# Kernel tuning notes

Measured on AMD Instinct MI355X. Metric: run time of the kernel, lower is better.

Reference implementation:

```python
"""Hybrid autoregressive decoder trunk: 4 layers, YOCO-style dual path.

Layers 1..DEPTH//2 (path A) mix tokens with an S5 diagonal complex state-space layer.
The residual stream after the last A layer (after its second macaron FFN) is
compressed once into a multi-head-latent-attention latent, a decoupled rotary key and
the up-projected per-head keys/values. Every later layer (path B) attends causally to
that single shared K/V with its own query-side projections (DeepSeek-V3 style MLA).
Every layer: macaron half-step SwiGLU FFN -> [token mixer || 4-head memory
cross-attention] behind one combined input projection and one output projection ->
macaron half-step SwiGLU FFN, each sub-layer wrapped in sandwich RMSNorm.

Inputs:  x (BATCH, SEQ, D_MODEL) f32, mem (BATCH, 256, D_MODEL) f32,
         positions (BATCH, SEQ) int32, plus parameters.
Output:  (BATCH, SEQ, D_MODEL).
"""
import math
import jax, jax.numpy as jnp
from jax import lax

D_MODEL = 2048
BATCH = 4
SEQ = 4096
DEPTH = 4

N_A_LAYERS = DEPTH // 2
N_B_LAYERS = DEPTH - N_A_LAYERS
MIX_WIDTH = D_MODEL
N_MEM = 256
MEM_HEADS = 4
MEM_HEAD_DIM = 128
MEM_WIDTH = MEM_HEADS * MEM_HEAD_DIM
TOK_WIDTH = MIX_WIDTH - MEM_WIDTH
S5_GROUP = 16
S5_GROUPS = TOK_WIDTH // S5_GROUP
S5_STATE = 64
S5_DT_MIN = 1e-3
S5_DT_MAX = 1e-1
MLA_NOPE = 128
MLA_ROPE = 64
MLA_V = 128
MLA_HEADS = TOK_WIDTH // MLA_V
MLA_Q_RANK = 512
MLA_KV_RANK = 512
ROPE_THETA = 10000.0
D_FF = 5632
Q_BLOCK = 128
EPS = 1e-6


def rmsnorm(x, g):
    xf = x.astype(jnp.float32)
    y = xf * lax.rsqrt(jnp.mean(xf * xf, axis=-1, keepdims=True) + EPS)
    return (y * g.astype(jnp.float32)).astype(x.dtype)


def swiglu(h, w_gate, w_up, w_down):
    return (jax.nn.silu(h @ w_gate) * (h @ w_up)) @ w_down


def rope_tables(positions):
    inv_freq = ROPE_THETA ** (-jnp.arange(0, MLA_ROPE, 2, dtype=jnp.float32) / MLA_ROPE)
    ang = positions.astype(jnp.float32)[..., None] * inv_freq
    return jnp.cos(ang), jnp.sin(ang)


def apply_rope(t, cos, sin):
    half = t.shape[-1] // 2
    tf = t.astype(jnp.float32)
    t1, t2 = tf[..., :half], tf[..., half:]
    return jnp.concatenate([t1 * cos - t2 * sin, t1 * sin + t2 * cos], axis=-1).astype(t.dtype)


def s5_mix(u, lam_re, lam_im, b_re, b_im, c_re, c_im, d, log_dt, w_glu, b_glu):
    """S5 MIMO diagonal SSM per channel group, ZOH, associative scan, then GLU.
    u (B, S, TOK_WIDTH) -> (B, S, TOK_WIDTH)."""
    bsz, seq, _ = u.shape
    f32 = jnp.float32
    uf = u.astype(f32).reshape(bsz, seq, S5_GROUPS, S5_GROUP)
    lam = lax.complex(lam_re.astype(f32), lam_im.astype(f32))
    dt = jnp.exp(log_dt.astype(f32))[:, None]
    lam_bar = jnp.exp(lam * dt)
    b = lax.complex(b_re.astype(f32), b_im.astype(f32))
    b_bar = ((lam_bar - 1.0) / lam)[..., None] * b
    bu = jnp.einsum('gpc,bsgc->bsgp', b_bar, uf.astype(jnp.complex64))
    a = jnp.broadcast_to(lam_bar, bu.shape)

    def combine(left, right):
        a_l, b_l = left
        a_r, b_r = right
        return a_r * a_l, a_r * b_l + b_r

    _, states = lax.associative_scan(combine, (a, bu), axis=1)
    c = lax.complex(c_re.astype(f32), c_im.astype(f32))
    y = jnp.real(jnp.einsum('gcp,bsgp->bsgc', c, states)) + d.astype(f32).reshape(S5_GROUPS, S5_GROUP) * uf
    y = jax.nn.gelu(y.reshape(bsz, seq, TOK_WIDTH))
    y = y * jax.nn.sigmoid(y @ w_glu.astype(f32) + b_glu.astype(f32))
    return y.astype(u.dtype)


def shared_latent_kv(x, kv_in_norm, w_dkv, kv_norm, w_uk, w_uv, w_kr, cos, sin):
    """Compressed KV latent + decoupled rotary key, computed once for all B layers."""
    bsz, seq, _ = x.shape
    h = rmsnorm(x, kv_in_norm)
    c_kv = rmsnorm(h @ w_dkv, kv_norm)
    k_nope = (c_kv @ w_uk).reshape(bsz, seq, MLA_HEADS, MLA_NOPE)
    v = (c_kv @ w_uv).reshape(bsz, seq, MLA_HEADS, MLA_V)
    k_rope = apply_rope(h @ w_kr, cos, sin)
    return k_nope, k_rope, v


def mla_attend(q_nope, q_rope, k_nope, k_rope, v):
    """Causal MLA attention swept in 128-query blocks over the key prefix."""
    bsz, seq = q_nope.shape[0], q_nope.shape[1]
    scale = (MLA_NOPE + MLA_ROPE) ** -0.5
    outs = []
    for start in range(0, seq, Q_BLOCK):
        end = start + Q_BLOCK
        s = (jnp.einsum('bqhd,bkhd->bhqk', q_nope[:, start:end], k_nope[:, :end])
             + jnp.einsum('bqhr,bkr->bhqk', q_rope[:, start:end], k_rope[:, :end]))
        s = s.astype(jnp.float32) * scale
        qi = jnp.arange(start, end)[:, None]
        ki = jnp.arange(end)[None, :]
        s = jnp.where(ki <= qi, s, -jnp.inf)
        p = jax.nn.softmax(s, axis=-1).astype(v.dtype)
        outs.append(jnp.einsum('bhqk,bkhd->bqhd', p, v[:, :end]))
    o = jnp.concatenate(outs, axis=1)
    return o.reshape(bsz, seq, MLA_HEADS * MLA_V)


def mem_attend(q, mem_k, mem_v):
    """q (B, S, MEM_WIDTH); mem_k/mem_v (B, N_MEM, H, hd). Full attention over memory tokens."""
    bsz, seq, _ = q.shape
    qh = q.reshape(bsz, seq, MEM_HEADS, MEM_HEAD_DIM)
    s = jnp.einsum('bqhd,bkhd->bhqk', qh, mem_k).astype(jnp.float32) * (MEM_HEAD_DIM ** -0.5)
    p = jax.nn.softmax(s, axis=-1).astype(mem_v.dtype)
    return jnp.einsum('bhqk,bkhd->bqhd', p, mem_v).reshape(bsz, seq, MEM_WIDTH)


def setup_inputs(seed: int = 0) -> dict:
    key = jax.random.key(seed)
    ks = iter(jax.random.split(key, 40))
    f32 = jnp.float32

    def nrm(shape, fan_in):
        return jax.random.normal(next(ks), shape, f32) * (fan_in ** -0.5)

    def gain(shape):
        return 1.0 + 0.02 * jax.random.normal(next(ks), shape, f32)

    x = jax.random.normal(next(ks), (BATCH, SEQ, D_MODEL), f32)
    mem = jax.random.normal(next(ks), (BATCH, N_MEM, D_MODEL), f32)
    offset = jax.random.randint(next(ks), (BATCH, 1), 0, 1024, dtype=jnp.int32)
    positions = offset + jnp.arange(SEQ, dtype=jnp.int32)[None, :]

    n_idx = jnp.arange(S5_STATE, dtype=f32)[None, None, :]
    lam_re = -0.5 + 0.01 * jax.random.normal(next(ks), (N_A_LAYERS, S5_GROUPS, S5_STATE), f32)
    lam_im = math.pi * n_idx + 0.01 * jax.random.normal(next(ks), (N_A_LAYERS, S5_GROUPS, S5_STATE), f32)
    log_dt = jax.random.uniform(next(ks), (N_A_LAYERS, S5_GROUPS), f32,
                                math.log(S5_DT_MIN), math.log(S5_DT_MAX))

    return {
        'x': x,
        'mem': mem,
        'positions': positions,
        'norms': gain((DEPTH, 6, D_MODEL)),
        'ffn_w_gate': nrm((DEPTH, 2, D_MODEL, D_FF), D_MODEL),
        'ffn_w_up': nrm((DEPTH, 2, D_MODEL, D_FF), D_MODEL),
        'ffn_w_down': nrm((DEPTH, 2, D_FF, D_MODEL), D_FF),
        'w_out': nrm((DEPTH, MIX_WIDTH, D_MODEL), MIX_WIDTH),
        'mem_norm': gain((DEPTH, D_MODEL)),
        'mem_w_kv': nrm((DEPTH, D_MODEL, 2 * MEM_WIDTH), D_MODEL),
        'a_w_in': nrm((N_A_LAYERS, D_MODEL, TOK_WIDTH + MEM_WIDTH), D_MODEL),
        's5_lambda_re': lam_re,
        's5_lambda_im': lam_im,
        's5_b_re': nrm((N_A_LAYERS, S5_GROUPS, S5_STATE, S5_GROUP), 2 * S5_GROUP),
        's5_b_im': nrm((N_A_LAYERS, S5_GROUPS, S5_STATE, S5_GROUP), 2 * S5_GROUP),
        's5_c_re': nrm((N_A_LAYERS, S5_GROUPS, S5_GROUP, S5_STATE), 2 * S5_STATE),
        's5_c_im': nrm((N_A_LAYERS, S5_GROUPS, S5_GROUP, S5_STATE), 2 * S5_STATE),
        's5_d': jax.random.normal(next(ks), (N_A_LAYERS, TOK_WIDTH), f32),
        's5_log_dt': log_dt,
        's5_w_glu': nrm((N_A_LAYERS, TOK_WIDTH, TOK_WIDTH), TOK_WIDTH),
        's5_b_glu': 0.01 * jax.random.normal(next(ks), (N_A_LAYERS, TOK_WIDTH), f32),
        'b_w_in': nrm((N_B_LAYERS, D_MODEL, MLA_Q_RANK + MEM_WIDTH), D_MODEL),
        'mla_q_norm': gain((N_B_LAYERS, MLA_Q_RANK)),
        'mla_w_uq': nrm((N_B_LAYERS, MLA_Q_RANK, MLA_HEADS * (MLA_NOPE + MLA_ROPE)), MLA_Q_RANK),
        'kv_in_norm': gain((D_MODEL,)),
        'w_dkv': nrm((D_MODEL, MLA_KV_RANK), D_MODEL),
        'kv_norm': gain((MLA_KV_RANK,)),
        'w_uk': nrm((MLA_KV_RANK, MLA_HEADS * MLA_NOPE), MLA_KV_RANK),
        'w_uv': nrm((MLA_KV_RANK, MLA_HEADS * MLA_V), MLA_KV_RANK),
        'w_kr': nrm((D_MODEL, MLA_ROPE), D_MODEL),
    }


def reference(x, mem, positions, norms, ffn_w_gate, ffn_w_up, ffn_w_down, w_out,
              mem_norm, mem_w_kv, a_w_in, s5_lambda_re, s5_lambda_im, s5_b_re, s5_b_im,
              s5_c_re, s5_c_im, s5_d, s5_log_dt, s5_w_glu, s5_b_glu, b_w_in, mla_q_norm,
              mla_w_uq, kv_in_norm, w_dkv, kv_norm, w_uk, w_uv, w_kr):
    bsz, seq, _ = x.shape
    n_mem = mem.shape[1]
    cos, sin = rope_tables(positions)
    cos_h, sin_h = cos[:, :, None, :], sin[:, :, None, :]
    k_nope = k_rope = v_shared = None

    for l in range(DEPTH):
        if l == N_A_LAYERS:
            k_nope, k_rope, v_shared = shared_latent_kv(x, kv_in_norm, w_dkv, kv_norm,
                                                        w_uk, w_uv, w_kr, cos, sin)
        g = norms[l]
        h = rmsnorm(x, g[0])
        x = x + 0.5 * rmsnorm(swiglu(h, ffn_w_gate[l, 0], ffn_w_up[l, 0], ffn_w_down[l, 0]), g[1])

        mkv = rmsnorm(mem, mem_norm[l]) @ mem_w_kv[l]
        mem_k = mkv[..., :MEM_WIDTH].reshape(bsz, n_mem, MEM_HEADS, MEM_HEAD_DIM)
        mem_v = mkv[..., MEM_WIDTH:].reshape(bsz, n_mem, MEM_HEADS, MEM_HEAD_DIM)

        h = rmsnorm(x, g[2])
        if l < N_A_LAYERS:
            z = h @ a_w_in[l]
            tok = s5_mix(z[..., :TOK_WIDTH], s5_lambda_re[l], s5_lambda_im[l], s5_b_re[l],
                         s5_b_im[l], s5_c_re[l], s5_c_im[l], s5_d[l], s5_log_dt[l],
                         s5_w_glu[l], s5_b_glu[l])
            q_mem = z[..., TOK_WIDTH:]
        else:
            j = l - N_A_LAYERS
            z = h @ b_w_in[j]
            c_q = rmsnorm(z[..., :MLA_Q_RANK], mla_q_norm[j])
            q = (c_q @ mla_w_uq[j]).reshape(bsz, seq, MLA_HEADS, MLA_NOPE + MLA_ROPE)
            q_nope = q[..., :MLA_NOPE]
            q_rope = apply_rope(q[..., MLA_NOPE:], cos_h, sin_h)
            tok = mla_attend(q_nope, q_rope, k_nope, k_rope, v_shared)
            q_mem = z[..., MLA_Q_RANK:]
        mem_o = mem_attend(q_mem, mem_k, mem_v)
        o = jnp.concatenate([tok, mem_o], axis=-1) @ w_out[l]
        x = x + rmsnorm(o, g[3])

        h = rmsnorm(x, g[4])
        x = x + 0.5 * rmsnorm(swiglu(h, ffn_w_gate[l, 1], ffn_w_up[l, 1], ffn_w_down[l, 1]), g[5])
    return x
```

## Files before the change

kernel.hip:

```cpp
#include <hip/hip_runtime.h>
#include <cstdio>
#include <cstdint>

#ifndef MK_PER_PHASE
#define MK_PER_PHASE 0
#endif

#ifndef EN_MASK
#define EN_MASK 0xFFFF
#endif
#define EN(b) ((EN_MASK >> (b)) & 1)
#ifndef REP_MASK
#define REP_MASK 0
#endif
#define REPG(b) ((REP_MASK >> (b)) & 1)
#ifndef NPASS
#define NPASS 1
#endif
constexpr int DM = 2048, BATCH = 4, SEQ = 4096, M = BATCH * SEQ, DEPTH = 4, NA = 2;
constexpr int NMEM = 256, MEMW = 512, TOKW = 1536, DFF = 5632;
constexpr int S5G = 96, S5P = 64, S5C = 16, S5T = 16, NCHUNK = M / S5T, CPB = SEQ / S5T;
constexpr int QRANK = 512, KVRANK = 512, NH = 12, DNOPE = 128, DROPE = 64, DQKH = 192, DVH = 128;
constexpr float EPS = 1e-6f;
constexpr int YGS = NCHUNK * 256;

#define GAS __attribute__((address_space(1)))
#define LAS __attribute__((address_space(3)))
typedef unsigned short bf16_t;
typedef short bf16x8 __attribute__((ext_vector_type(8)));
typedef short s16x4 __attribute__((ext_vector_type(4)));
typedef float f32x4 __attribute__((ext_vector_type(4)));
typedef float f32x2 __attribute__((ext_vector_type(2)));
typedef float f32x16 __attribute__((ext_vector_type(16)));
typedef unsigned u32x4 __attribute__((ext_vector_type(4)));
typedef unsigned u32x2 __attribute__((ext_vector_type(2)));

__device__ __forceinline__ unsigned cvt_pk_bf16(float lo, float hi) { unsigned r; asm volatile("v_cvt_pk_bf16_f32 %0, %1, %2" : "=v"(r) : "v"(lo), "v"(hi)); return r; }
__device__ __forceinline__ u32x4 pack8(f32x4 a, f32x4 b) { u32x4 w; w.x = cvt_pk_bf16(a[0], a[1]); w.y = cvt_pk_bf16(a[2], a[3]); w.z = cvt_pk_bf16(b[0], b[1]); w.w = cvt_pk_bf16(b[2], b[3]); return w; }
__device__ __forceinline__ float bf2f(unsigned short b) { return __uint_as_float(((unsigned)b) << 16); }
__device__ __forceinline__ void unpack8(u32x4 w, float* o) { o[0] = __uint_as_float(w.x << 16); o[1] = __uint_as_float(w.x & 0xffff0000u); o[2] = __uint_as_float(w.y << 16); o[3] = __uint_as_float(w.y & 0xffff0000u);
    o[4] = __uint_as_float(w.z << 16); o[5] = __uint_as_float(w.z & 0xffff0000u); o[6] = __uint_as_float(w.w << 16); o[7] = __uint_as_float(w.w & 0xffff0000u); }
__device__ __forceinline__ float fast_sigmoid(float v) { return __builtin_amdgcn_rcpf(1.0f + __builtin_amdgcn_exp2f(-1.4426950408889634f * v)); }
__device__ __forceinline__ float gelu_tanh(float v) { const float u = 0.7978845608028654f * (v + 0.044715f * v * v * v); const float t = 1.0f - 2.0f * __builtin_amdgcn_rcpf(__builtin_amdgcn_exp2f(2.885390081777927f * u) + 1.0f); return 0.5f * v * (1.0f + t); }

namespace pg8 {
constexpr int BM = 256, BK = 64, HALF = 128, HTB = HALF * BK * 2, STAGE_BYTES = 8 * HTB, NXCD = 8, WGM = 8;
__host__ __device__ __forceinline__ int lds_byte(int r, int c) { const int st = (r >> 4) * 2 + (c >> 5), rr = r & 15, cc = c & 31, ob = rr * 64 + cc * 2; return st * 1024 + (ob ^ (((ob >> 9) & 1) << 5)); }
__host__ __device__ __forceinline__ void stage_rc(int b, int& R, int& C) { const int st = b / 1024, sb = b % 1024, swz = sb ^ (((sb >> 9) & 1) << 5); R = (st >> 1) * 16 + swz / 64; C = (st & 1) * 32 + (swz % 64) / 2; }
__host__ __device__ __forceinline__ int perm32(int rho) { const int n = rho >> 4, i = rho & 15; return 8 * (i >> 2) + 4 * n + (i & 3); }

struct Unit { int pm, pn; };
struct Gemm { const bf16_t* A; const bf16_t* Bt; int K; int lda; int ldb; };

struct StaticOrder {
    int nM, nN, nwg, G, c;
    __device__ __forceinline__ void init(int nM_, int nN_, int G_, int c_) { nM = nM_; nN = nN_; nwg = nM * nN; G = G_; c = c_; }
    __device__ __forceinline__ bool next(int i, Unit& u) const {
        const long L = (long)i * G + c; if (L >= nwg) return false;
        int wgid = (int)L; { const int q = nwg / NXCD, r = nwg % NXCD, xcd = wgid % NXCD, off = wgid / NXCD; wgid = (xcd < r ? xcd * (q + 1) : r * (q + 1) + (xcd - r) * q) + off; }
        const int nig = WGM * nN, gid = wgid / nig, fm = gid * WGM, gsz = (nM - fm) < WGM ? (nM - fm) : WGM;
        u.pm = fm + ((wgid % nig) % gsz); u.pn = (wgid % nig) / gsz; return true;
    }
};
struct S5Order {
    int G, c;
    __device__ __forceinline__ bool next(int i, Unit& u) const { const int L = i * G + c; if (L >= S5G * 4) return false; u.pm = L; u.pn = L >> 2; return true; }
};
struct MemKvOrder {
    int G, c;
    __device__ __forceinline__ bool next(int i, Unit& u) const { const int L = i * G + c; if (L >= 64) return false; const int l = L >> 4, r = L & 15; u.pm = l * 4 + (r >> 2); u.pn = l * 4 + (r & 3); return true; }
};

struct EpiBf16 {
    static constexpr bool PERM = true;
    bf16_t* O; int ldc;
    __device__ __forceinline__ void operator()(const f32x4 (&acc)[2][2][4][2], const Unit& u, int wr, int wc, int fr, int fq) const {
        const int row0 = u.pm * BM + wr * 64 + fr, col0 = u.pn * BM + wc * 32 + 8 * fq;
#pragma unroll
        for (int ai = 0; ai < 2; ++ai)
#pragma unroll
            for (int m = 0; m < 4; ++m) { bf16_t* rowp = O + (size_t)(row0 + ai * HALF + m * 16) * ldc + col0;
#pragma unroll
                for (int bj = 0; bj < 2; ++bj) *(u32x4*)(rowp + bj * HALF) = pack8(acc[ai][bj][m][0], acc[ai][bj][m][1]); }
    }
};
struct EpiMemKv {
    static constexpr bool PERM = true;
    bf16_t* O;
    __device__ __forceinline__ void operator()(const f32x4 (&acc)[2][2][4][2], const Unit& u, int wr, int wc, int fr, int fq) const {
        const int row0 = u.pm * BM + wr * 64 + fr, col0 = (u.pn & 3) * BM + wc * 32 + 8 * fq;
#pragma unroll
        for (int ai = 0; ai < 2; ++ai)
#pragma unroll
            for (int m = 0; m < 4; ++m) { bf16_t* rowp = O + (size_t)(row0 + ai * HALF + m * 16) * 1024 + col0;
#pragma unroll
                for (int bj = 0; bj < 2; ++bj) *(u32x4*)(rowp + bj * HALF) = pack8(acc[ai][bj][m][0], acc[ai][bj][m][1]); }
    }
};
struct EpiSwiGLU {
    static constexpr bool PERM = true;
    bf16_t* O;
    __device__ __forceinline__ void operator()(const f32x4 (&acc)[2][2][4][2], const Unit& u, int wr, int wc, int fr, int fq) const {
        const int row0 = u.pm * BM + wr * 64 + fr, col0 = u.pn * HALF + wc * 32 + 8 * fq;
#pragma unroll
        for (int ai = 0; ai < 2; ++ai)
#pragma unroll
            for (int m = 0; m < 4; ++m) { bf16_t* rowp = O + (size_t)(row0 + ai * HALF + m * 16) * DFF + col0;
                f32x4 v0, v1;
#pragma unroll
                for (int j = 0; j < 4; ++j) { const float g0 = acc[ai][0][m][0][j], g1 = acc[ai][0][m][1][j]; v0[j] = g0 * fast_sigmoid(g0) * acc[ai][1][m][0][j]; v1[j] = g1 * fast_sigmoid(g1) * acc[ai][1][m][1][j]; }
                *(u32x4*)rowp = pack8(v0, v1); }
    }
};
struct EpiAin {
    static constexpr bool PERM = true;
    bf16_t* UH; bf16_t* QM;
    __device__ __forceinline__ void operator()(const f32x4 (&acc)[2][2][4][2], const Unit& u, int wr, int wc, int fr, int fq) const {
        const int row0 = u.pm * BM + wr * 64 + fr;
#pragma unroll
        for (int ai = 0; ai < 2; ++ai)
#pragma unroll
            for (int m = 0; m < 4; ++m) { const int row = row0 + ai * HALF + m * 16;
#pragma unroll
                for (int bj = 0; bj < 2; ++bj) { const int c0 = u.pn * BM + bj * HALF + wc * 32 + 8 * fq; const u32x4 w = pack8(acc[ai][bj][m][0], acc[ai][bj][m][1]);
                    if (u.pn < 6) *(u32x4*)(UH + ((size_t)(c0 >> 4) * NCHUNK + (row >> 4)) * 384 + (row & 15) * 16 + (c0 & 15)) = w;
                    else *(u32x4*)(QM + (size_t)row * MEMW + (c0 - TOKW)) = w; } }
    }
};
struct EpiS5State {
    static constexpr bool PERM = false;
    float* SE;
    __device__ __forceinline__ void operator()(const f32x4 (&acc)[2][2][4][2], const Unit& u, int wr, int wc, int fr, int fq) const {
        const int row0 = u.pm * BM + wr * 64 + fr, col0 = wc * 32 + 4 * fq;
#pragma unroll
        for (int ai = 0; ai < 2; ++ai)
#pragma unroll
            for (int m = 0; m < 4; ++m) { float* rowp = SE + (size_t)(row0 + ai * HALF + m * 16) * 128 + col0;
#pragma unroll
                for (int n = 0; n < 2; ++n) *(f32x4*)(rowp + n * 16) = acc[ai][0][m][n]; }
    }
};
struct EpiS5Out {
    static constexpr bool PERM = true;
    bf16_t* Y;
    __device__ __forceinline__ void operator()(const f32x4 (&acc)[2][2][4][2], const Unit& u, int wr, int wc, int fr, int fq) const {
        const int row0 = u.pm * BM + wr * 64 + fr, col0 = wc * 32 + 8 * fq;
#pragma unroll
        for (int ai = 0; ai < 2; ++ai)
#pragma unroll
            for (int m = 0; m < 4; ++m) { bf16_t* rowp = Y + (size_t)(row0 + ai * HALF + m * 16) * 256 + col0;
#pragma unroll
                for (int bj = 0; bj < 2; ++bj) { f32x4 v0, v1;
#pragma unroll
                    for (int j = 0; j < 4; ++j) { v0[j] = gelu_tanh(acc[ai][bj][m][0][j]); v1[j] = gelu_tanh(acc[ai][bj][m][1][j]); }
                    *(u32x4*)(rowp + bj * HALF) = pack8(v0, v1); } }
    }
};
struct EpiGlu {
    static constexpr bool PERM = true;
    const bf16_t* Y; const float* bias; bf16_t* CAT;
    __device__ __forceinline__ void operator()(const f32x4 (&acc)[2][2][4][2], const Unit& u, int wr, int wc, int fr, int fq) const {
        const int row0 = u.pm * BM + wr * 64 + fr;
#pragma unroll
        for (int bj = 0; bj < 2; ++bj) { const int c0 = u.pn * BM + bj * HALF + wc * 32 + 8 * fq;
            const f32x4 b0 = *(const f32x4*)(bias + c0), b1 = *(const f32x4*)(bias + c0 + 4);
#pragma unroll
            for (int ai = 0; ai < 2; ++ai)
#pragma unroll
                for (int m = 0; m < 4; ++m) { const int row = row0 + ai * HALF + m * 16;
                    const u32x4 yw = *(const u32x4*)(Y + (size_t)(c0 >> 4) * YGS + (size_t)(row >> 4) * 256 + (row & 15) * 16 + (c0 & 15));
                    float y[8]; unpack8(yw, y); f32x4 v0, v1;
#pragma unroll
                    for (int j = 0; j < 4; ++j) { v0[j] = y[j] * fast_sigmoid(acc[ai][bj][m][0][j] + b0[j]); v1[j] = y[4 + j] * fast_sigmoid(acc[ai][bj][m][1][j] + b1[j]); }
                    *(u32x4*)(CAT + (size_t)row * DM + c0) = pack8(v0, v1); asm volatile("" ::: "memory"); } }
    }
};
__device__ __forceinline__ void ssq_partial(const f32x4 (&acc)[2][2][4][2], int ai, int m, float* SSQ, int row, int pn, int wc, int fq) {
    float s = 0.f;
#pragma unroll
    for (int bj = 0; bj < 2; ++bj)
#pragma unroll
        for (int n = 0; n < 2; ++n) { const f32x4 x = acc[ai][bj][m][n]; s += (x[0] * x[0] + x[1] * x[1]) + (x[2] * x[2] + x[3] * x[3]); }
    s += __shfl_xor(s, 16); s += __shfl_xor(s, 32);
    if (fq == 0) SSQ[(size_t)row * 8 + pn * 4 + wc] = s;
}
struct EpiBin {
    static constexpr bool PERM = true;
    bf16_t* CQ; float* SSQ; bf16_t* QM;
    __device__ __forceinline__ void operator()(const f32x4 (&acc)[2][2][4][2], const Unit& u, int wr, int wc, int fr, int fq) const {
        const int row0 = u.pm * BM + wr * 64 + fr;
#pragma unroll
        for (int ai = 0; ai < 2; ++ai)
#pragma unroll
            for (int m = 0; m < 4; ++m) { const int row = row0 + ai * HALF + m * 16;
                if (u.pn < 2) ssq_partial(acc, ai, m, SSQ, row, u.pn, wc, fq);
#pragma unroll
                for (int bj = 0; bj < 2; ++bj) { const int c0 = u.pn * BM + bj * HALF + wc * 32 + 8 * fq; const u32x4 w = pack8(acc[ai][bj][m][0], acc[ai][bj][m][1]);
                    if (u.pn < 2) *(u32x4*)(CQ + (size_t)row * QRANK + c0) = w; else *(u32x4*)(QM + (size_t)row * MEMW + (c0 - QRANK)) = w; } }
    }
};
__device__ __forceinline__ float rstd_from_ssq(const float* SSQ, int row) { const f32x4 a = *(const f32x4*)(SSQ + (size_t)row * 8), b = *(const f32x4*)(SSQ + (size_t)row * 8 + 4);
    return 1.0f / sqrtf(((a[0] + a[1]) + (a[2] + a[3]) + (b[0] + b[1]) + (b[2] + b[3])) * (1.0f / 512.0f) + EPS); }
__device__ __forceinline__ void rope_store(f32x4 t1, f32x4 t2, const float* cs, const float* sn, int row, int i0, bf16_t* dst  ) {
    const f32x4 c = *(const f32x4*)(cs + (size_t)row * 32 + i0), s = *(const f32x4*)(sn + (size_t)row * 32 + i0);
    const f32x4 o1 = t1 * c - t2 * s, o2 = t1 * s + t2 * c;
    u32x2 w1, w2; w1.x = cvt_pk_bf16(o1[0], o1[1]); w1.y = cvt_pk_bf16(o1[2], o1[3]); w2.x = cvt_pk_bf16(o2[0], o2[1]); w2.y = cvt_pk_bf16(o2[2], o2[3]);
    *(u32x2*)(dst + i0) = w1; *(u32x2*)(dst + 32 + i0) = w2;
}
struct EpiUq {
    static constexpr bool PERM = true;
    const float* SSQ; const float* cs; const float* sn; bf16_t* Q;
    __device__ __forceinline__ void operator()(const f32x4 (&acc)[2][2][4][2], const Unit& u, int wr, int wc, int fr, int fq) const {
        const int row0 = u.pm * BM + wr * 64 + fr;
#pragma unroll
        for (int ai = 0; ai < 2; ++ai)
#pragma unroll
            for (int m = 0; m < 4; ++m) { const int row = row0 + ai * HALF + m * 16; const float rs = rstd_from_ssq(SSQ, row);
#pragma unroll
                for (int bj = 0; bj < 2; ++bj) { const int c0 = u.pn * BM + bj * HALF + wc * 32 + 8 * fq; const int h = c0 / DQKH, j = c0 - h * DQKH;
                    const f32x4 a0 = acc[ai][bj][m][0] * rs, a1 = acc[ai][bj][m][1] * rs;
                    if (j < DNOPE) *(u32x4*)(Q + (size_t)row * (NH * DQKH) + c0) = pack8(a0, a1);
                    else rope_store(a0, a1, cs, sn, row, ((j - DNOPE) >> 3) * 4, Q + (size_t)row * (NH * DQKH) + h * DQKH + DNOPE); }
                asm volatile("" ::: "memory"); }
    }
};
struct EpiDkv {
    static constexpr bool PERM = true;
    bf16_t* CKV; float* SSQ; const float* cs; const float* sn; bf16_t* KR;
    __device__ __forceinline__ void operator()(const f32x4 (&acc)[2][2][4][2], const Unit& u, int wr, int wc, int fr, int fq) const {
        const int row0 = u.pm * BM + wr * 64 + fr;
#pragma unroll
        for (int ai = 0; ai < 2; ++ai)
#pragma unroll
            for (int m = 0; m < 4; ++m) { const int row = row0 + ai * HALF + m * 16;
                if (u.pn < 2) { ssq_partial(acc, ai, m, SSQ, row, u.pn, wc, fq);
#pragma unroll
                    for (int bj = 0; bj < 2; ++bj) *(u32x4*)(CKV + (size_t)row * KVRANK + u.pn * BM + bj * HALF + wc * 32 + 8 * fq) = pack8(acc[ai][bj][m][0], acc[ai][bj][m][1]); }
                else if (wc < 2) rope_store(acc[ai][0][m][0], acc[ai][0][m][1], cs, sn, row, (wc * 4 + fq) * 4, KR + (size_t)row * DROPE);
                asm volatile("" ::: "memory"); }
    }
};
struct EpiUkv {
    static constexpr bool PERM = true;
    const float* SSQ; bf16_t* KN; bf16_t* VV;
    __device__ __forceinline__ void operator()(const f32x4 (&acc)[2][2][4][2], const Unit& u, int wr, int wc, int fr, int fq) const {
        const int row0 = u.pm * BM + wr * 64 + fr; bf16_t* base = u.pn < 6 ? KN : VV; const int colt = (u.pn < 6 ? u.pn : u.pn - 6) * BM + wc * 32 + 8 * fq;
#pragma unroll
        for (int ai = 0; ai < 2; ++ai)
#pragma unroll
            for (int m = 0; m < 4; ++m) { const int row = row0 + ai * HALF + m * 16; const float rs = rstd_from_ssq(SSQ, row);
#pragma unroll
                for (int bj = 0; bj < 2; ++bj) *(u32x4*)(base + (size_t)row * TOKW + colt + bj * HALF) = pack8(acc[ai][bj][m][0] * rs, acc[ai][bj][m][1] * rs);
                asm volatile("" ::: "memory"); }
    }
};

template <class Epi, class Sched, int AMODE = 0, bool ALIGN_EPI = true>
__device__ __forceinline__ void gemm_phase(LAS unsigned char* lds, const Gemm g, const Sched& S, const Epi& E) {
    int tid = threadIdx.x; asm volatile("" : "+v"(tid));
    const int wid = __builtin_amdgcn_readfirstlane(tid >> 6), lane = tid & 63, wr = wid >> 2, wc = wid & 3, fr = lane & 15, fq = lane >> 4;
    const int nt = g.K / BK;
    unsigned voffA[2], voffB[2];
#pragma unroll
    for (int i = 0; i < 2; ++i) { int R, C; stage_rc(tid * 16 + i * 8192, R, C); const int Rb = Epi::PERM ? ((R & ~31) + perm32(R & 31)) : R;
        if (AMODE == 0) voffA[i] = (unsigned)(R * g.lda + C) * 2u; else voffA[i] = (unsigned)((C >> 4) * YGS + (R >> 4) * 256 + (R & 15) * 16 + (C & 15)) * 2u;
        voffB[i] = (unsigned)(Rb * g.ldb + C) * 2u; }
    const size_t kstepA = AMODE == 0 ? (size_t)(BK * 2) : (size_t)4 * YGS * 2, kstepB = (size_t)(BK * 2);
    const size_t hstepA = AMODE == 0 ? (size_t)HALF * g.lda * 2 : (size_t)8 * 256 * 2, hstepB = (size_t)HALF * g.ldb * 2;
    const size_t tstepA = 2 * hstepA, tstepB = 2 * hstepB;
    const unsigned ldsw = (unsigned)wid * 1024u;
    const int aoff = lds_byte(wr * 64 + fr, fq * 8), boff = lds_byte(wc * 32 + fr, fq * 8);
#define PG8_SA(b, h) (((b) * 2 + (h)) * HTB)
#define PG8_SB(b, h) ((4 + (b) * 2 + (h)) * HTB)
#define PG8_STAGE(bufoff, gbase, voff) do { _Pragma("unroll") for (int _i = 0; _i < 2; ++_i) \
        __builtin_amdgcn_global_load_lds((const unsigned*)((const char*)(gbase) + (voff)[_i]), (LAS unsigned*)(lds + (bufoff) + ldsw + _i * 8192), 16, 0, 0); } while (0)
#define PG8_LDA(dst, b, h) do { _Pragma("unroll") for (int m = 0; m < 4; ++m) _Pragma("unroll") for (int k = 0; k < 2; ++k) dst[m][k] = *(const LAS bf16x8*)(lds + PG8_SA(b, h) + aoff + m * 2048 + k * 1024); } while (0)
#define PG8_LDB(dst, b, h) do { _Pragma("unroll") for (int n = 0; n < 2; ++n) _Pragma("unroll") for (int k = 0; k < 2; ++k) dst[n][k] = *(const LAS bf16x8*)(lds + PG8_SB(b, h) + boff + n * 2048 + k * 1024); } while (0)
#define PG8_MMA(ai, bj, At, Bt) do { __builtin_amdgcn_s_setprio(1); _Pragma("unroll") for (int m = 0; m < 4; ++m) _Pragma("unroll") for (int n = 0; n < 2; ++n) _Pragma("unroll") for (int k = 0; k < 2; ++k) \
        acc[ai][bj][m][n] = __builtin_amdgcn_mfma_f32_16x16x32_bf16(Bt[n][k], At[m][k], acc[ai][bj][m][n], 0, 0, 0); __builtin_amdgcn_s_setprio(0); } while (0)
#define PG8_WAIT_V(n) asm volatile("s_waitcnt vmcnt(" #n ")" ::: "memory")
#define PG8_WAIT_L(n) asm volatile("s_waitcnt lgkmcnt(" #n ")" ::: "memory")
#define PG8_BAR __builtin_amdgcn_s_barrier()
#define PG8_SCHED __builtin_amdgcn_sched_barrier(0)
    Unit cur, nxt; int ui = 0;
    if (!S.next(0, cur)) return;
    f32x4 acc[2][2][4][2];
#pragma unroll
    for (int a = 0; a < 2; ++a)
#pragma unroll
        for (int b = 0; b < 2; ++b)
#pragma unroll
            for (int m = 0; m < 4; ++m)
#pragma unroll
                for (int n = 0; n < 2; ++n) acc[a][b][m][n] = (f32x4){0.f, 0.f, 0.f, 0.f};
    bf16x8 At[4][2], B0[2][2], B1[2][2];
    const char* cA = (const char*)g.A + (size_t)cur.pm * tstepA; const char* cB = (const char*)g.Bt + (size_t)cur.pn * tstepB;
    PG8_STAGE(PG8_SB(0, 0), cB, voffB); PG8_STAGE(PG8_SB(0, 1), cB + hstepB, voffB); PG8_STAGE(PG8_SA(0, 0), cA, voffA); PG8_STAGE(PG8_SA(0, 1), cA + hstepA, voffA);
    if (wr == 1) PG8_BAR;
    PG8_WAIT_V(2); PG8_BAR;
    PG8_STAGE(PG8_SB(1, 0), cB + kstepB, voffB); PG8_STAGE(PG8_SA(1, 0), cA + kstepA, voffA); PG8_STAGE(PG8_SB(1, 1), cB + hstepB + kstepB, voffB);
    PG8_WAIT_V(6); PG8_BAR;
    for (;;) {
        const bool has_next = S.next(ui + 1, nxt);
        const char* nA = has_next ? (const char*)g.A + (size_t)nxt.pm * tstepA : cA; const char* nB = has_next ? (const char*)g.Bt + (size_t)nxt.pn * tstepB : cB;
#pragma unroll 1
        for (int t = 0; t < nt; t += 2) {
            const bool last = (t == nt - 2);
            const char* a1 = cA + (size_t)(t + 1) * kstepA;
            const char* a2 = last ? nA : cA + (size_t)(t + 2) * kstepA; const char* b2 = last ? nB : cB + (size_t)(t + 2) * kstepB;
            const char* a3 = a2 + kstepA; const char* b3 = b2 + kstepB;
            PG8_LDB(B0, 0, 0); PG8_LDB(B1, 0, 1); PG8_SCHED; PG8_LDA(At, 0, 0); PG8_STAGE(PG8_SA(1, 1), a1 + hstepA, voffA);
            PG8_WAIT_V(8); PG8_WAIT_L(0); PG8_BAR; PG8_MMA(0, 0, At, B0); PG8_MMA(0, 1, At, B1); PG8_BAR; PG8_SCHED;
            PG8_LDA(At, 0, 1); PG8_STAGE(PG8_SB(0, 0), b2, voffB); PG8_STAGE(PG8_SB(0, 1), b2 + hstepB, voffB); PG8_STAGE(PG8_SA(0, 0), a2, voffA);
            PG8_WAIT_V(8); PG8_WAIT_L(0); PG8_BAR; PG8_MMA(1, 0, At, B0); PG8_MMA(1, 1, At, B1); PG8_BAR; PG8_SCHED;
            PG8_LDB(B0, 1, 0); PG8_LDB(B1, 1, 1); PG8_SCHED; PG8_LDA(At, 1, 0); PG8_STAGE(PG8_SA(0, 1), a2 + hstepA, voffA);
            PG8_WAIT_V(8); PG8_WAIT_L(0); PG8_BAR; PG8_MMA(0, 0, At, B0); PG8_MMA(0, 1, At, B1); PG8_BAR; PG8_SCHED;
            PG8_LDA(At, 1, 1); PG8_STAGE(PG8_SB(1, 0), b3, voffB); PG8_STAGE(PG8_SB(1, 1), b3 + hstepB, voffB); PG8_STAGE(PG8_SA(1, 0), a3, voffA);
            PG8_WAIT_V(8); PG8_WAIT_L(0); PG8_BAR; PG8_MMA(1, 0, At, B0); PG8_MMA(1, 1, At, B1); PG8_BAR; PG8_SCHED;
        }
        if constexpr (ALIGN_EPI) { if (wr == 0) PG8_BAR; }
        E(acc, cur, wr, wc, fr, fq);
        if (!has_next) break;
#pragma unroll
        for (int a = 0; a < 2; ++a)
#pragma unroll
            for (int b = 0; b < 2; ++b)
#pragma unroll
                for (int m = 0; m < 4; ++m)
#pragma unroll
                    for (int n = 0; n < 2; ++n) acc[a][b][m][n] = (f32x4){0.f, 0.f, 0.f, 0.f};
        cur = nxt; cA = nA; cB = nB; ++ui;
        if constexpr (ALIGN_EPI) { if (wr == 1) PG8_BAR; }
    }
    PG8_WAIT_V(0);
    if constexpr (!ALIGN_EPI) { if (wr == 0) PG8_BAR; }
    PG8_BAR;
#undef PG8_SA
#undef PG8_SB
#undef PG8_STAGE
#undef PG8_LDA
#undef PG8_LDB
#undef PG8_MMA
#undef PG8_WAIT_V
#undef PG8_WAIT_L
#undef PG8_BAR
#undef PG8_SCHED
}
}

namespace att {
#define SBAR() __builtin_amdgcn_sched_barrier(0)
__device__ __forceinline__ int v_st(int k, int c) { const int kk = (k & ~0xC) | ((k & 4) << 1) | ((k & 8) >> 1); return ((kk >> 3) * 4 + (c >> 5)) * 512 + ((kk & 7) * 32 + (c & 31)) * 2; }
__device__ __forceinline__ int v_rd_base(int lane) { return ((lane & 3) << 3) | (((lane >> 2) & 3) << 6) | (((lane >> 4) & 1) << 5) | (((lane >> 5) & 1) << 8); }
constexpr int v_rd_off(int d0, int ks, int half) { return d0 * 512 + ks * 4096 + half * 2048; }
__device__ __forceinline__ int crow(int r, int hi) { return (r & 3) + 8 * (r >> 2) + 4 * hi; }
constexpr int SHM_V = 64 * 128 * 2;
__device__ __forceinline__ void mask_tile(f32x16& p0, f32x16& p1, int dq) {
    const float NEG = -__builtin_inff();
#pragma unroll
    for (int r = 0; r < 16; ++r) { const int c = (r & 3) + 8 * (r >> 2); if (dq - c < 0) p0[r] = NEG; if (dq - c - 32 < 0) p1[r] = NEG; }
}
__device__ __forceinline__ void partialSM(f32x16& p0, f32x16& p1, float& m_reg, float& mn, float& alpha, const float C2  ) {
    float pmax = p0[0];
#pragma unroll
    for (int r = 1; r < 16; ++r) pmax = fmaxf(pmax, p0[r]);
#pragma unroll
    for (int r = 0; r < 16; ++r) pmax = fmaxf(pmax, p1[r]);
    { auto rr = __builtin_amdgcn_permlane32_swap(__float_as_uint(pmax), __float_as_uint(pmax), false, false); pmax = fmaxf(__uint_as_float(rr[0]), __uint_as_float(rr[1])); }
    if (__builtin_expect(__all((pmax - m_reg) * C2 <= 11.5f), 1)) { mn = m_reg; alpha = 1.f; }
    else { mn = fmaxf(m_reg, pmax); alpha = __builtin_amdgcn_exp2f((m_reg - mn) * C2); m_reg = mn; }
    const float mnL = -mn * C2;
#pragma unroll
    for (int r = 0; r < 16; ++r) p0[r] = fmaf(p0[r], C2, mnL);
#pragma unroll
    for (int r = 0; r < 16; ++r) p1[r] = fmaf(p1[r], C2, mnL);
#pragma unroll
    for (int r = 0; r < 16; ++r) p0[r] = __builtin_amdgcn_exp2f(p0[r]);
}
__device__ __forceinline__ void finishSM(f32x16& p0, f32x16& p1, float alpha, float& l_reg, bf16x8& pa0, bf16x8& pa1, bf16x8& pa2, bf16x8& pa3) {
#pragma unroll
    for (int r = 0; r < 16; ++r) p1[r] = __builtin_amdgcn_exp2f(p1[r]);
    float ps = 0;
#pragma unroll
    for (int r = 0; r < 16; ++r) ps += p0[r];
#pragma unroll
    for (int r = 0; r < 16; ++r) ps += p1[r];
    { auto rr = __builtin_amdgcn_permlane32_swap(__float_as_uint(ps), __float_as_uint(ps), false, false); ps = __uint_as_float(rr[0]) + __uint_as_float(rr[1]); }
    l_reg = l_reg * alpha + ps;
#define PK4(P, B_, OUT) do { unsigned a0 = cvt_pk_bf16(P[B_+0], P[B_+1]), a1 = cvt_pk_bf16(P[B_+2], P[B_+3]); \
        unsigned b0 = cvt_pk_bf16(P[B_+4], P[B_+5]), b1 = cvt_pk_bf16(P[B_+6], P[B_+7]); \
        auto r0 = __builtin_amdgcn_permlane32_swap(a0, b0, false, false); auto r1 = __builtin_amdgcn_permlane32_swap(a1, b1, false, false); \
        u32x4 w = {r0[0], r1[0], r0[1], r1[1]}; OUT = *reinterpret_cast<bf16x8*>(&w); } while (0)
    PK4(p0, 0, pa0); PK4(p0, 8, pa1); PK4(p1, 0, pa2); PK4(p1, 8, pa3);
#undef PK4
}
template <int KB, int DQK>
__device__ __forceinline__ void qkt(f32x16& p0, f32x16& p1, const LAS unsigned char* K_lds, int r32, int hi, const bf16x8* qr) {
    constexpr int KROW = DQK * 2, SHM_K = 64 * KROW;
    p0 = f32x16{}; p1 = f32x16{};
    const int sw = (r32 & 7) << 4;
#pragma unroll
    for (int d0 = 0; d0 < DQK / 16; ++d0) { const LAS unsigned char* a = K_lds + KB * SHM_K + r32 * KROW + ((d0 * 32 + hi * 16) ^ sw);
        const bf16x8 b0 = *(const LAS bf16x8*)a, b1 = *(const LAS bf16x8*)(a + 32 * KROW);
        p0 = __builtin_amdgcn_mfma_f32_32x32x16_bf16(b0, qr[d0], p0, 0, 0, 0);
        p1 = __builtin_amdgcn_mfma_f32_32x32x16_bf16(b1, qr[d0], p1, 0, 0, 0); }
}
template <int VB>
__device__ __forceinline__ void pv_tile(f32x16* o, int vb0, bf16x8 pa0, bf16x8 pa1, bf16x8 pa2, bf16x8 pa3) {
#define TRRD(dst, off) asm volatile("ds_read_b64_tr_b16 %0, %1 offset:%2" : "=&v"(dst) : "v"(vb0), "i"(off) : "memory")
#define PV_D0(d0) do { s16x4 l0, l1, l2, l3, h0, h1, h2, h3; constexpr int b_ = VB * SHM_V + v_rd_off(d0, 0, 0); \
        TRRD(l0, b_); TRRD(h0, b_ + 2048); TRRD(l1, b_ + 4096); TRRD(h1, b_ + 6144); TRRD(l2, b_ + 8192); TRRD(h2, b_ + 10240); TRRD(l3, b_ + 12288); TRRD(h3, b_ + 14336); \
        asm volatile("s_waitcnt lgkmcnt(0)" ::: "memory"); SBAR(); \
        o[d0] = __builtin_amdgcn_mfma_f32_32x32x16_bf16(pa0, (bf16x8){l0[0], l0[1], l0[2], l0[3], h0[0], h0[1], h0[2], h0[3]}, o[d0], 0, 0, 0); \
        o[d0] = __builtin_amdgcn_mfma_f32_32x32x16_bf16(pa1, (bf16x8){l1[0], l1[1], l1[2], l1[3], h1[0], h1[1], h1[2], h1[3]}, o[d0], 0, 0, 0); \
        o[d0] = __builtin_amdgcn_mfma_f32_32x32x16_bf16(pa2, (bf16x8){l2[0], l2[1], l2[2], l2[3], h2[0], h2[1], h2[2], h2[3]}, o[d0], 0, 0, 0); \
        o[d0] = __builtin_amdgcn_mfma_f32_32x32x16_bf16(pa3, (bf16x8){l3[0], l3[1], l3[2], l3[3], h3[0], h3[1], h3[2], h3[3]}, o[d0], 0, 0, 0); } while (0)
    PV_D0(0); PV_D0(1); PV_D0(2); PV_D0(3);
#undef PV_D0
#undef TRRD
}
template <int DQK, bool CAUSAL>
__device__ __forceinline__ void attn_unit(LAS unsigned char* lds, const bf16_t* Q, int ldq, const bf16_t* Kn, int ldk, const bf16_t* Kr, int ldkr, const bf16_t* V, int ldv,
                                          bf16_t* O, int ldo, int q0, int NT, float C2) {
    constexpr int KROW = DQK * 2, SHM_K = 64 * KROW, ND = DQK / 16;
    int tid = threadIdx.x; asm volatile("" : "+v"(tid));
    const int wid = __builtin_amdgcn_readfirstlane(tid >> 6), lane = tid & 63, r32 = lane & 31, hi = lane >> 5;
    LAS unsigned char* V_lds = lds; LAS unsigned char* K_lds = lds + 2 * SHM_V;
    LAS float* ws = (LAS float*)(lds + 2 * SHM_V + 2 * SHM_K) + wid * 64; LAS float* li_l = ws; LAS float* al_l = ws + 32;
    bf16x8 qr[ND];
#pragma unroll
    for (int d0 = 0; d0 < ND; ++d0) qr[d0] = *(const bf16x8*)(Q + (size_t)(wid * 32 + r32) * ldq + d0 * 16 + hi * 8);
    float m_reg = -1e30f, l_reg = 0.f; f32x16 o[4] = {};
    const int sr = tid >> 4, sc = (tid & 15) * 8, vst0 = v_st(sr, sc), vst1 = v_st(32 + sr, sc);
    const int kws0 = sr * KROW + ((sc * 2) ^ ((sr & 7) << 4)), kws1 = kws0 + 32 * KROW;
    const int rr_ = tid >> 3, rc_ = (tid & 7) * 8, kwsr = rr_ * KROW + ((256 + rc_ * 2) ^ ((rr_ & 7) << 4));
    const int vb0 = (int)(unsigned)(uintptr_t)V_lds + v_rd_base(lane);
    const int qlo = q0 + wid * 32, qm = qlo + r32 - 4 * hi;
    bf16x8 st_v0, st_v1, st_k0, st_k1, st_kr;
#define ATT_LOAD(t) do { const int kb_ = (t) * 64; \
        st_v0 = *(const bf16x8*)(V + (size_t)(kb_ + sr) * ldv + sc); st_v1 = *(const bf16x8*)(V + (size_t)(kb_ + 32 + sr) * ldv + sc); \
        st_k0 = *(const bf16x8*)(Kn + (size_t)(kb_ + sr) * ldk + sc); st_k1 = *(const bf16x8*)(Kn + (size_t)(kb_ + 32 + sr) * ldk + sc); \
        if constexpr (DQK == 192) st_kr = *(const bf16x8*)(Kr + (size_t)(kb_ + rr_) * ldkr + rc_); } while (0)
#define ATT_WRITE(BUF) do { *(LAS bf16x8*)(V_lds + (BUF) * SHM_V + vst0) = st_v0; *(LAS bf16x8*)(V_lds + (BUF) * SHM_V + vst1) = st_v1; \
        *(LAS bf16x8*)(K_lds + (BUF) * SHM_K + kws0) = st_k0; *(LAS bf16x8*)(K_lds + (BUF) * SHM_K + kws1) = st_k1; \
        if constexpr (DQK == 192) *(LAS bf16x8*)(K_lds + (BUF) * SHM_K + kwsr) = st_kr; } while (0)
#define ATT_STEP(BUF, t) do { \
        ATT_WRITE(BUF); __syncthreads(); \
        if ((t) + 1 < NT) ATT_LOAD((t) + 1); \
        f32x16 p0, p1; qkt<BUF, DQK>(p0, p1, K_lds, r32, hi, qr); \
        if constexpr (CAUSAL) { const int kb_ = (t) * 64; if (kb_ + 63 > qlo) mask_tile(p0, p1, qm - kb_); } \
        float mn, alpha; partialSM(p0, p1, m_reg, mn, alpha, C2); \
        if (__any(alpha < 1.f)) { if (hi == 0) al_l[r32] = alpha; asm volatile("s_waitcnt lgkmcnt(0)" ::: "memory"); \
            _Pragma("unroll") for (int d_ = 0; d_ < 4; ++d_) _Pragma("unroll") for (int r = 0; r < 16; ++r) o[d_][r] *= al_l[crow(r, hi)]; } \
        bf16x8 pa0, pa1, pa2, pa3; finishSM(p0, p1, alpha, l_reg, pa0, pa1, pa2, pa3); SBAR(); \
        pv_tile<BUF>(o, vb0, pa0, pa1, pa2, pa3); } while (0)
    ATT_LOAD(0);
    for (int t = 0; t < NT; t += 2) { ATT_STEP(0, t); ATT_STEP(1, t + 1); }
#undef ATT_LOAD
#undef ATT_WRITE
#undef ATT_STEP
    if (hi == 0) li_l[r32] = l_reg; asm volatile("s_waitcnt lgkmcnt(0)" ::: "memory");
    float rli[16];
#pragma unroll
    for (int r = 0; r < 16; ++r) rli[r] = __builtin_amdgcn_rcpf(li_l[crow(r, hi)]);
    bf16_t* Ow = O + (size_t)(wid * 32) * ldo;
#pragma unroll
    for (int r = 0; r < 16; ++r) { const int orow = crow(r, hi);
#pragma unroll
        for (int d0 = 0; d0 < 4; ++d0) { const float v = o[d0][r] * rli[r]; const float vn = __shfl_xor(v, 1);
            if ((r32 & 1) == 0) *(unsigned*)(Ow + (size_t)orow * ldo + d0 * 32 + r32) = cvt_pk_bf16(v, vn); } }
    __syncthreads();
}
#undef SBAR
__constant__ unsigned char MLA_BINS[16][8] = {
    {0x0F, 0x08, 0xFF, 0xFF, 0xFF, 0xFF, 0xFF, 0xFF}, {0x1F, 0x18, 0x00, 0xFF, 0xFF, 0xFF, 0xFF, 0xFF}, {0x2F, 0x09, 0xFF, 0xFF, 0xFF, 0xFF, 0xFF, 0xFF}, {0x0E, 0x19, 0xFF, 0xFF, 0xFF, 0xFF, 0xFF, 0xFF},
    {0x1E, 0x29, 0x10, 0xFF, 0xFF, 0xFF, 0xFF, 0xFF}, {0x2E, 0x0A, 0xFF, 0xFF, 0xFF, 0xFF, 0xFF, 0xFF}, {0x0D, 0x1A, 0xFF, 0xFF, 0xFF, 0xFF, 0xFF, 0xFF}, {0x1D, 0x2A, 0x20, 0xFF, 0xFF, 0xFF, 0xFF, 0xFF},
    {0x2D, 0x0B, 0xFF, 0xFF, 0xFF, 0xFF, 0xFF, 0xFF}, {0x0C, 0x1B, 0xFF, 0xFF, 0xFF, 0xFF, 0xFF, 0xFF}, {0x1C, 0x2B, 0xFF, 0xFF, 0xFF, 0xFF, 0xFF, 0xFF}, {0x2C, 0x28, 0x03, 0xFF, 0xFF, 0xFF, 0xFF, 0xFF},
    {0x07, 0x17, 0x06, 0x01, 0xFF, 0xFF, 0xFF, 0xFF}, {0x27, 0x16, 0x05, 0x13, 0xFF, 0xFF, 0xFF, 0xFF}, {0x26, 0x15, 0x25, 0x23, 0x11, 0xFF, 0xFF, 0xFF}, {0x04, 0x14, 0x24, 0x02, 0x12, 0x22, 0x21, 0xFF}};
}

constexpr size_t MiB = 1u << 20;
constexpr size_t al256(size_t x) { return (x + 255) & ~(size_t)255; }
constexpr size_t WS_CTL = 0, CTL_ZERO_BYTES = 64 * 1024;
constexpr size_t SZ_GU = (size_t)2 * DFF * DM * 2, SZ_DN = (size_t)DM * DFF * 2;
constexpr size_t WS_GU = 1 * MiB, WS_DN = WS_GU + 8 * SZ_GU, WS_WOUT = WS_DN + 8 * SZ_DN;
constexpr size_t WS_MEMW = WS_WOUT + (size_t)4 * DM * DM * 2;
constexpr size_t WS_AIN = WS_MEMW + (size_t)4 * 1024 * DM * 2;
constexpr size_t WS_GLU = WS_AIN + (size_t)2 * DM * DM * 2;
constexpr size_t WS_BIN = WS_GLU + (size_t)2 * TOKW * TOKW * 2;
constexpr size_t WS_UQ = WS_BIN + (size_t)2 * 1024 * DM * 2;
constexpr size_t WS_DKV = WS_UQ + (size_t)2 * NH * DQKH * QRANK * 2;
constexpr size_t WS_UKV = WS_DKV + (size_t)768 * DM * 2;
constexpr size_t WS_TF = WS_UKV + (size_t)3072 * KVRANK * 2;
constexpr size_t WS_GM = WS_TF + (size_t)2 * S5G * 256 * 384 * 2;
constexpr size_t WS_L16 = WS_GM + (size_t)2 * S5G * 256 * 256 * 2;
constexpr size_t WS_COS = WS_L16 + (size_t)2 * S5G * S5P * 2 * 4, WS_SIN = WS_COS + (size_t)M * 32 * 4;
constexpr size_t WS_MEMN = WS_SIN + (size_t)M * 32 * 4;
constexpr size_t WS_MKV = WS_MEMN + (size_t)4 * 1024 * DM * 2;
constexpr size_t WS_HB = WS_MKV + (size_t)4 * 1024 * 1024 * 2;
constexpr size_t WS_FB = WS_HB + (size_t)M * DM * 2;
constexpr size_t WS_CAT = WS_FB + (size_t)M * DM * 2;
constexpr size_t WS_QMEM = WS_CAT + (size_t)M * DM * 2;
constexpr size_t WS_HKV = WS_QMEM + (size_t)M * MEMW * 2;
constexpr size_t WS_CKV = WS_HKV + (size_t)M * DM * 2;
constexpr size_t WS_SSQ = WS_CKV + (size_t)M * KVRANK * 2;
constexpr size_t WS_KR = WS_SSQ + (size_t)2 * M * 8 * 4;
constexpr size_t WS_KN = WS_KR + (size_t)M * DROPE * 2, WS_VV = WS_KN + (size_t)M * TOKW * 2;
constexpr size_t WS_XB = WS_VV + (size_t)M * TOKW * 2;
constexpr size_t WS_ACT = WS_XB + (size_t)M * DM * 2;
constexpr size_t WS_UH = WS_ACT;
constexpr size_t WS_SEND = WS_UH + (size_t)S5G * NCHUNK * 384 * 2;
constexpr size_t WS_Y = WS_SEND + (size_t)S5G * NCHUNK * 128 * 4;
constexpr size_t WS_CQ = WS_ACT, WS_Q = WS_CQ + (size_t)M * QRANK * 2;
constexpr size_t WS_END = WS_ACT + (size_t)M * DFF * 2;
static_assert(WS_Y + (size_t)S5G * NCHUNK * 256 * 2 <= WS_END && WS_Q + (size_t)M * NH * DQKH * 2 <= WS_END, "mixer scratch fits the activation buffer");
static_assert(WS_END <= (size_t)1408 * MiB, "d_ws map");

constexpr int NWAVES = 8;
constexpr int RING_OFF = 0, RING_BYTES = 131072;
constexpr int LDSCTL_OFF = RING_BYTES, MISC_OFF = LDSCTL_OFF + 320;
constexpr int LDS_BYTES = 147456;

typedef GAS unsigned gu32;
#define RLX_AGENT __ATOMIC_RELAXED, __HIP_MEMORY_SCOPE_AGENT
#define LDS_WAIT() asm volatile("s_waitcnt lgkmcnt(0)" ::: "memory")
#define VM_WAIT() asm volatile("s_waitcnt vmcnt(0)" ::: "memory")
__device__ __forceinline__ unsigned f2bf(float f) { unsigned u = __builtin_bit_cast(unsigned, f); return (u + 0x7fffu + ((u >> 16) & 1u)) >> 16; }
__device__ __forceinline__ unsigned pk2(float lo, float hi) { return f2bf(lo) | (f2bf(hi) << 16); }

#define XB_TMO      128
#define XB_XCNT(j)  (256  + 64 * (j))
#define XB_XSUB(j)  (1280 + 64 * (j))
#define XB_XGEN(j)  (2304 + 64 * (j))
#define XB_TOP      3328
#define XB_TOPGEN   3392
#define XCD_BAR_WORDS 3456
#define XB_SPIN_CAP (1u << 18)
__device__ __forceinline__ unsigned xb_ld(unsigned* p)              { return __hip_atomic_load(p, __ATOMIC_RELAXED, __HIP_MEMORY_SCOPE_AGENT); }
__device__ __forceinline__ unsigned xb_add(unsigned* p, unsigned v) { return __hip_atomic_fetch_add(p, v, __ATOMIC_RELAXED, __HIP_MEMORY_SCOPE_AGENT); }
__device__ __forceinline__ unsigned xb_xcc_id() { return (unsigned)__builtin_amdgcn_s_getreg((3 << 11) | 20) & 0xFu; }
#define XB_SPIN(cond, bar) do { unsigned _sp = 0; while (cond) { __builtin_amdgcn_s_sleep(1); \
    if ((++_sp & 255u) == 0u) { if (xb_ld(&(bar)[XB_TMO])) break; if (_sp > XB_SPIN_CAP) { atomicAdd(&(bar)[XB_TMO], 1u); break; } } } } while (0)
struct XcdBarrier { unsigned* bar; unsigned x; volatile LAS unsigned* st; };
__device__ __forceinline__ XcdBarrier xcd_barrier_post(unsigned* bar, volatile LAS unsigned* st) {
    XcdBarrier b; b.bar = bar; b.x = xb_xcc_id(); b.st = st;
    if (threadIdx.x == 0) (void)xb_add(&bar[XB_XCNT(b.x)], 1u);
    return b;
}
__device__ __forceinline__ void xcd_barrier_complete(unsigned* bar, unsigned x, unsigned& nloc, unsigned& nx) {
    const unsigned G = gridDim.x * gridDim.y * gridDim.z;
    unsigned sum, cnt, mine, sp = 0u;
    for (;;) {
        sum = 0u; cnt = 0u; mine = 0u;
#pragma unroll
        for (unsigned j = 0; j < 16; ++j) { const unsigned c = xb_ld(&bar[XB_XCNT(j)]); sum += c; cnt += (c > 0u) ? 1u : 0u; mine = (j == x) ? c : mine; }
        if (sum == G) break;
        __builtin_amdgcn_s_sleep(1);
        if ((++sp & 255u) == 0u) { if (xb_ld(&bar[XB_TMO])) break; if (sp > XB_SPIN_CAP) { atomicAdd(&bar[XB_TMO], 1u); break; } }
    }
    nloc = mine > 0u ? mine : 1u; nx = cnt > 0u ? cnt : 1u;
}
__device__ __forceinline__ void xcd_barrier(const XcdBarrier& b) {
    asm volatile("s_waitcnt vmcnt(0)" ::: "memory");
    __syncthreads();
    if (threadIdx.x == 0) {
        unsigned* bar = b.bar;
        __builtin_amdgcn_s_waitcnt(0);
        unsigned nloc = b.st[0], nx = b.st[1];
        if (nloc == 0u) { xcd_barrier_complete(bar, b.x, nloc, nx); b.st[0] = nloc; b.st[1] = nx; }
        const unsigned old = xb_add(&bar[XB_XSUB(b.x)], 1u);
        const unsigned gen = old / nloc;
        if (old + 1u == (gen + 1u) * nloc) {
            __builtin_amdgcn_fence(__ATOMIC_RELEASE, "agent");
            asm volatile("s_waitcnt vmcnt(0)" ::: "memory");
            const unsigned og = xb_add(&bar[XB_TOP], 1u);
            const unsigned tg = og / nx;
            if (og + 1u == (tg + 1u) * nx) xb_add(&bar[XB_TOPGEN], 1u);
            else XB_SPIN(xb_ld(&bar[XB_TOPGEN]) == tg, bar);
            __builtin_amdgcn_fence(__ATOMIC_ACQUIRE, "agent");
            xb_add(&bar[XB_XGEN(b.x)], 1u);
            asm volatile("s_waitcnt vmcnt(0)" ::: "memory");
        } else {
            XB_SPIN(xb_ld(&bar[XB_XGEN(b.x)]) == gen, bar);
            __builtin_amdgcn_fence(__ATOMIC_ACQUIRE, "agent");
            asm volatile("s_waitcnt vmcnt(0)" ::: "memory");
        }
    }
    __syncthreads();
}

struct Args { const float* in[30]; float* out; unsigned char* wsp; int ph_lo, ph_hi; };
struct Frame {
    LAS unsigned char* lds;
    int tid, lane, wave, vcu, G;
};
__device__ __forceinline__ float wave_sum(float v) {
#pragma unroll
    for (int o = 1; o < 64; o <<= 1) v += __shfl_xor(v, o);
    return v;
}
__device__ __forceinline__ void sincos_d(double a, float& s, float& c) {
    const double n = __builtin_rint(a * 0.63661977236758134308); const float r = (float)(__builtin_fma(-n, 1.57079632679489661923, a) - n * 6.123233995736766e-17);
    const float r2 = r * r;
    const float sp = r * (1.0f + r2 * (-1.6666667e-1f + r2 * (8.3333333e-3f + r2 * (-1.9841270e-4f + r2 * (2.7557319e-6f + r2 * (-2.5052108e-8f))))));
    const float cp = 1.0f + r2 * (-0.5f + r2 * (4.1666667e-2f + r2 * (-1.3888889e-3f + r2 * (2.4801587e-5f + r2 * (-2.7557319e-7f + r2 * 2.0876757e-9f)))));
    const int q = (int)((long long)n & 3);
    const float ss = (q & 1) ? cp : sp, cc = (q & 1) ? sp : cp;
    s = (q & 2) ? -ss : ss; c = ((q + 1) & 2) ? -cc : cc;
}

__constant__ double ROPE_INV_FREQ[32] = {1.0, 0.7498942093324559, 0.5623413251903491, 0.4216965034285822, 0.31622776601683794, 0.23713737056616552, 0.1778279410038923, 0.1333521432163324, 0.1, 0.07498942093324558, 0.05623413251903491, 0.042169650342858224, 0.03162277660168379, 0.023713737056616554, 0.01778279410038923, 0.01333521432163324, 0.01, 0.007498942093324558, 0.005623413251903491, 0.004216965034285823, 0.0031622776601683794, 0.0023713737056616554, 0.0017782794100389228, 0.001333521432163324, 0.001, 0.0007498942093324559, 0.0005623413251903491, 0.00042169650342858224, 0.00031622776601683794, 0.00023713737056616554, 0.00017782794100389227, 0.0001333521432163324};
enum { MAP_PLAIN = 0, MAP_GATE = 1, MAP_UP = 2, MAP_ROPE64 = 3, MAP_UQ = 4 };
__device__ __forceinline__ int rope_pos(int d) { const int half = d >> 5, i = d & 31; return 8 * (i >> 2) + 4 * half + (i & 3); }
__device__ __forceinline__ int map_row(int mode, int n) {
    if (mode == MAP_GATE) return (n >> 7) * 256 + (n & 127);
    if (mode == MAP_UP) return (n >> 7) * 256 + 128 + (n & 127);
    if (mode == MAP_ROPE64) return rope_pos(n);
    if (mode == MAP_UQ) { const int h = n / DQKH, j = n - h * DQKH; return j < DNOPE ? n : h * DQKH + DNOPE + rope_pos(j - DNOPE); }
    return n;
}
__device__ __forceinline__ void transpose_item(const float* W, int K, int N, bf16_t* WT, int ldo, int row_off, int mode, const float* kgain, LAS float* scr, int item, int lane) {
    const int nblk = N / 32, kb = item / nblk, nb = item % nblk, k0 = 64 * kb, n0 = 32 * nb;
#pragma unroll 8
    for (int i = 0; i < 32; ++i) { const int kk = 2 * i + (lane >> 5); scr[kk * 33 + (lane & 31)] = W[(size_t)(k0 + kk) * N + n0 + (lane & 31)]; }
    LDS_WAIT(); asm volatile("" ::: "memory");
    const int c = lane & 7;
    float gk[8];
#pragma unroll
    for (int e = 0; e < 8; ++e) gk[e] = kgain ? kgain[k0 + 8 * c + e] : 1.0f;
#pragma unroll
    for (int j = 0; j < 4; ++j) { const int n = (lane >> 3) + 8 * j; const LAS float* s = scr + (8 * c) * 33 + n;
        u32x4 o; o.x = pk2(s[0 * 33] * gk[0], s[1 * 33] * gk[1]); o.y = pk2(s[2 * 33] * gk[2], s[3 * 33] * gk[3]); o.z = pk2(s[4 * 33] * gk[4], s[5 * 33] * gk[5]); o.w = pk2(s[6 * 33] * gk[6], s[7 * 33] * gk[7]);
        *(GAS u32x4*)(WT + (size_t)(row_off + map_row(mode, n0 + n)) * ldo + k0 + 8 * c) = o; }
    LDS_WAIT(); asm volatile("" ::: "memory");
}
__device__ __forceinline__ void rms_row_to_bf16(const float* xrow, const float* gain, bf16_t* orow, int lane, bf16_t* xbrow = nullptr) {
    f32x4 v[8]; float s = 0.f;
#pragma unroll
    for (int j = 0; j < 4; ++j) { v[2 * j] = *(const f32x4*)(xrow + j * 512 + lane * 8); v[2 * j + 1] = *(const f32x4*)(xrow + j * 512 + lane * 8 + 4); }
    if (xbrow) {
#pragma unroll
        for (int j = 0; j < 4; ++j) *(u32x4*)(xbrow + j * 512 + lane * 8) = pack8(v[2 * j], v[2 * j + 1]); }
#pragma unroll
    for (int j = 0; j < 8; ++j) s += (v[j][0] * v[j][0] + v[j][1] * v[j][1]) + (v[j][2] * v[j][2] + v[j][3] * v[j][3]);
    const float rstd = 1.0f / sqrtf(wave_sum(s) * (1.0f / DM) + EPS);
#pragma unroll
    for (int j = 0; j < 4; ++j) { const f32x4 g0 = *(const f32x4*)(gain + j * 512 + lane * 8), g1 = *(const f32x4*)(gain + j * 512 + lane * 8 + 4);
        *(u32x4*)(orow + j * 512 + lane * 8) = pack8(v[2 * j] * rstd * g0, v[2 * j + 1] * rstd * g1); }
}
__device__ __forceinline__ void s5_precompute_item(const Args& a, unsigned char* ws, LAS unsigned char* lds, int la, int g, int tid) {
    LAS float* lp_re = (LAS float*)lds;
    LAS float* lp_im = lp_re + 17 * 64;
    LAS float* bb_re = lp_im + 17 * 64;
    LAS float* bb_im = bb_re + 64 * 16;
    LAS float* cc_re = bb_im + 64 * 16;
    LAS float* cc_im = cc_re + 16 * 64;
    LAS float* km = cc_im + 16 * 64;
    LAS float* dd = km + 16 * 256;
    const float* lam_re = a.in[11] + (size_t)(la * S5G + g) * S5P; const float* lam_im = a.in[12] + (size_t)(la * S5G + g) * S5P;
    const float* b_re = a.in[13] + (size_t)(la * S5G + g) * S5P * S5C; const float* b_im = a.in[14] + (size_t)(la * S5G + g) * S5P * S5C;
    const float* c_re = a.in[15] + (size_t)(la * S5G + g) * S5C * S5P; const float* c_im = a.in[16] + (size_t)(la * S5G + g) * S5C * S5P;
    const float* dvec = a.in[17] + (size_t)la * TOKW + g * S5C;
    const float dt = expf(a.in[18][la * S5G + g]);
    if (tid < 64) { const int p = tid; const float lr = lam_re[p], li = lam_im[p];
        const double ad = (double)lr * (double)dt, bd = (double)li * (double)dt;
        for (int j = 0; j <= 16; ++j) { float s, c; sincos_d(bd * j, s, c); const float mag = expf((float)(ad * j)); lp_re[j * 64 + p] = mag * c; lp_im[j * 64 + p] = mag * s; }
        float sb, cb, sh, ch; sincos_d(bd, sb, cb); sincos_d(0.5 * bd, sh, ch); (void)ch;
        const float af = (float)ad; const float em1 = af * (1.f + af * (0.5f + af * (1.f / 6 + af * (1.f / 24 + af * (1.f / 120 + af * (1.f / 720))))));
        const float xr = em1 * cb - 2.f * sh * sh, xi = (em1 + 1.f) * sb;
        const float den = 1.f / (lr * lr + li * li); const float cr = (xr * lr + xi * li) * den, ci = (xi * lr - xr * li) * den;
        for (int c = 0; c < 16; ++c) { const float br = b_re[p * 16 + c], bi = b_im[p * 16 + c]; bb_re[p * 16 + c] = cr * br - ci * bi; bb_im[p * 16 + c] = cr * bi + ci * br; }
        float* l16 = (float*)(ws + WS_L16) + ((size_t)(la * S5G + g) * S5P + p) * 2; l16[0] = lp_re[16 * 64 + p]; l16[1] = lp_im[16 * 64 + p];
    }
    for (int i = tid; i < 1024; i += 512) { cc_re[i] = c_re[i]; cc_im[i] = c_im[i]; }
    if (tid < 16) dd[tid] = dvec[tid];
    __syncthreads();
    for (int e = tid; e < 4096; e += 512) { const int j = e >> 8, co = (e >> 4) & 15, ci = e & 15; float s = 0.f;
        for (int p = 0; p < 64; ++p) { const float zr = cc_re[co * 64 + p] * lp_re[j * 64 + p] - cc_im[co * 64 + p] * lp_im[j * 64 + p], zi = cc_re[co * 64 + p] * lp_im[j * 64 + p] + cc_im[co * 64 + p] * lp_re[j * 64 + p];
            s += zr * bb_re[p * 16 + ci] - zi * bb_im[p * 16 + ci]; }
        km[e] = s; }
    __syncthreads();
    bf16_t* TF = (bf16_t*)(ws + WS_TF) + ((size_t)(la * S5G + g) * 256) * 384;
    for (int pc = tid; pc < 256 * 48; pc += 512) { const int n = pc / 48, k0 = (pc % 48) * 8, to = n >> 4, co = n & 15; float v[8];
        if (k0 < 256) { const int ti = k0 >> 4, ci0 = k0 & 15, j = to - ti;
#pragma unroll
            for (int e = 0; e < 8; ++e) v[e] = j >= 0 ? km[(j * 16 + co) * 16 + ci0 + e] + ((j == 0 && ci0 + e == co) ? dd[co] : 0.f) : 0.f; }
        else { const int im = k0 >= 320, p0 = (k0 - 256) & 63;
#pragma unroll
            for (int e = 0; e < 8; ++e) { const int p = p0 + e; const float cr = cc_re[co * 64 + p], ci = cc_im[co * 64 + p], lr = lp_re[(to + 1) * 64 + p], li = lp_im[(to + 1) * 64 + p];
                v[e] = im ? -(cr * li + ci * lr) : (cr * lr - ci * li); } }
        u32x4 o; o.x = pk2(v[0], v[1]); o.y = pk2(v[2], v[3]); o.z = pk2(v[4], v[5]); o.w = pk2(v[6], v[7]);
        *(GAS u32x4*)(TF + (size_t)n * 384 + k0) = o; }
    bf16_t* GMo = (bf16_t*)(ws + WS_GM) + ((size_t)(la * S5G + g) * 256) * 256;
    for (int pc = tid; pc < 256 * 32; pc += 512) { const int q = pc >> 5, k0 = (pc & 31) * 8, t = k0 >> 4, c0 = k0 & 15; float v[8];
        if (q < 128) { const int p = q & 63, im = q >> 6; const float lr = lp_re[(15 - t) * 64 + p], li = lp_im[(15 - t) * 64 + p];
#pragma unroll
            for (int e = 0; e < 8; ++e) { const float br = bb_re[p * 16 + c0 + e], bi = bb_im[p * 16 + c0 + e]; v[e] = im ? (lr * bi + li * br) : (lr * br - li * bi); } }
        else {
#pragma unroll
            for (int e = 0; e < 8; ++e) v[e] = 0.f; }
        u32x4 o; o.x = pk2(v[0], v[1]); o.y = pk2(v[2], v[3]); o.z = pk2(v[4], v[5]); o.w = pk2(v[6], v[7]);
        *(GAS u32x4*)(GMo + (size_t)q * 256 + k0) = o; }
    __syncthreads();
}
__device__ __forceinline__ void p0_prologue(const Args& a, Frame& F) {
    unsigned char* ws = a.wsp;
    for (int it = F.vcu; it < NA * S5G; it += F.G) s5_precompute_item(a, ws, F.lds, it / S5G, it % S5G, F.tid);
    LAS float* scr = (LAS float*)(F.lds + RING_OFF + F.wave * 16384);
    const int gw = F.vcu * NWAVES + F.wave, NGW = F.G * NWAVES;
    constexpr int I_FF = (DM / 64) * (DFF / 32), I_DN = (DFF / 64) * (DM / 32), I_WO = (DM / 64) * (DM / 32), I_MK = (DM / 64) * (1024 / 32), I_AI = I_WO, I_GL = (TOKW / 64) * (TOKW / 32),
                  I_BI = I_MK, I_UQ = (QRANK / 64) * (NH * DQKH / 32), I_DK = (DM / 64) * (KVRANK / 32), I_KR = (DM / 64) * (DROPE / 32), I_UK = (KVRANK / 64) * (TOKW / 32);
    constexpr int NITEMS = 8 * I_FF * 2 + 8 * I_DN + 4 * I_WO + 4 * I_MK + 2 * I_AI + 2 * I_GL + 2 * I_BI + 2 * I_UQ + I_DK + I_KR + 2 * I_UK;
    for (int it = gw; it < NITEMS; it += NGW) {
        int r = it;
        if (r < 8 * I_FF) { const int f = r / I_FF; transpose_item(a.in[4] + (size_t)f * DM * DFF, DM, DFF, (bf16_t*)(ws + WS_GU + f * SZ_GU), DM, 0, MAP_GATE, nullptr, scr, r % I_FF, F.lane); continue; } r -= 8 * I_FF;
        if (r < 8 * I_FF) { const int f = r / I_FF; transpose_item(a.in[5] + (size_t)f * DM * DFF, DM, DFF, (bf16_t*)(ws + WS_GU + f * SZ_GU), DM, 0, MAP_UP, nullptr, scr, r % I_FF, F.lane); continue; } r -= 8 * I_FF;
        if (r < 8 * I_DN) { const int f = r / I_DN; transpose_item(a.in[6] + (size_t)f * DFF * DM, DFF, DM, (bf16_t*)(ws + WS_DN + f * SZ_DN), DFF, 0, MAP_PLAIN, nullptr, scr, r % I_DN, F.lane); continue; } r -= 8 * I_DN;
        if (r < 4 * I_WO) { const int f = r / I_WO; transpose_item(a.in[7] + (size_t)f * DM * DM, DM, DM, (bf16_t*)(ws + WS_WOUT) + (size_t)f * DM * DM, DM, 0, MAP_PLAIN, nullptr, scr, r % I_WO, F.lane); continue; } r -= 4 * I_WO;
        if (r < 4 * I_MK) { const int f = r / I_MK; transpose_item(a.in[9] + (size_t)f * DM * 1024, DM, 1024, (bf16_t*)(ws + WS_MEMW) + (size_t)f * 1024 * DM, DM, 0, MAP_PLAIN, nullptr, scr, r % I_MK, F.lane); continue; } r -= 4 * I_MK;
        if (r < 2 * I_AI) { const int f = r / I_AI; transpose_item(a.in[10] + (size_t)f * DM * DM, DM, DM, (bf16_t*)(ws + WS_AIN) + (size_t)f * DM * DM, DM, 0, MAP_PLAIN, nullptr, scr, r % I_AI, F.lane); continue; } r -= 2 * I_AI;
        if (r < 2 * I_GL) { const int f = r / I_GL; transpose_item(a.in[19] + (size_t)f * TOKW * TOKW, TOKW, TOKW, (bf16_t*)(ws + WS_GLU) + (size_t)f * TOKW * TOKW, TOKW, 0, MAP_PLAIN, nullptr, scr, r % I_GL, F.lane); continue; } r -= 2 * I_GL;
        if (r < 2 * I_BI) { const int f = r / I_BI; transpose_item(a.in[21] + (size_t)f * DM * 1024, DM, 1024, (bf16_t*)(ws + WS_BIN) + (size_t)f * 1024 * DM, DM, 0, MAP_PLAIN, nullptr, scr, r % I_BI, F.lane); continue; } r -= 2 * I_BI;
        if (r < 2 * I_UQ) { const int f = r / I_UQ; transpose_item(a.in[23] + (size_t)f * QRANK * NH * DQKH, QRANK, NH * DQKH, (bf16_t*)(ws + WS_UQ) + (size_t)f * NH * DQKH * QRANK, QRANK, 0, MAP_UQ, a.in[22] + f * QRANK, scr, r % I_UQ, F.lane); continue; } r -= 2 * I_UQ;
        if (r < I_DK) { transpose_item(a.in[25], DM, KVRANK, (bf16_t*)(ws + WS_DKV), DM, 0, MAP_PLAIN, nullptr, scr, r, F.lane); continue; } r -= I_DK;
        if (r < I_KR) { transpose_item(a.in[29], DM, DROPE, (bf16_t*)(ws + WS_DKV), DM, KVRANK, MAP_ROPE64, nullptr, scr, r, F.lane); continue; } r -= I_KR;
        if (r < I_UK) { transpose_item(a.in[27], KVRANK, TOKW, (bf16_t*)(ws + WS_UKV), KVRANK, 0, MAP_PLAIN, a.in[26], scr, r, F.lane); continue; } r -= I_UK;
        transpose_item(a.in[28], KVRANK, TOKW, (bf16_t*)(ws + WS_UKV), KVRANK, TOKW, MAP_PLAIN, a.in[26], scr, r, F.lane);
    }
    for (int m = gw; m < M; m += NGW) rms_row_to_bf16(a.in[0] + (size_t)m * DM, a.in[3], (bf16_t*)(ws + WS_HB) + (size_t)m * DM, F.lane, (bf16_t*)(ws + WS_XB) + (size_t)m * DM);
    for (int m = gw; m < 4 * 1024; m += NGW) { const int l = m >> 10, r = m & 1023; rms_row_to_bf16(a.in[1] + (size_t)r * DM, a.in[8] + l * DM, (bf16_t*)(ws + WS_MEMN) + (size_t)m * DM, F.lane); }
    const int* pos = (const int*)a.in[2];
    for (int e = (F.vcu * 512 + F.tid); e < M * 32; e += F.G * 512) { const int tok = e >> 5, i = e & 31;
        const double inv = ROPE_INV_FREQ[i];
        float s, c; sincos_d((double)pos[tok] * inv, s, c); ((float*)(ws + WS_COS))[e] = c; ((float*)(ws + WS_SIN))[e] = s; }
}
__device__ __forceinline__ void thin_phase(Frame& F, const bf16_t* fsrc, const bf16_t* xbsrc, bf16_t* xbdst, float* xout, const float* gpost, float scale, const float* gnext, bf16_t* hb, const float* gkv, bf16_t* hkv) {
    const int gw = F.vcu * NWAVES + F.wave, NGW = F.G * NWAVES, lane = F.lane;
    for (int m = gw; m < M; m += NGW) {
        const bf16_t* fr = fsrc + (size_t)m * DM; const bf16_t* xr = xbsrc + (size_t)m * DM;
        float f[32]; float xv[32]; f32x4 x[8];
#pragma unroll
        for (int j = 0; j < 4; ++j) { unpack8(*(const u32x4*)(fr + j * 512 + lane * 8), f + 8 * j); unpack8(*(const u32x4*)(xr + j * 512 + lane * 8), xv + 8 * j); }
#pragma unroll
        for (int j = 0; j < 8; ++j) x[j] = (f32x4){xv[4 * j], xv[4 * j + 1], xv[4 * j + 2], xv[4 * j + 3]};
        float s = 0.f;
#pragma unroll
        for (int j = 0; j < 32; ++j) s += f[j] * f[j];
        const float rf = scale / sqrtf(wave_sum(s) * (1.0f / DM) + EPS);
        float s2 = 0.f;
#pragma unroll
        for (int j = 0; j < 4; ++j) { const f32x4 g0 = *(const f32x4*)(gpost + j * 512 + lane * 8), g1 = *(const f32x4*)(gpost + j * 512 + lane * 8 + 4);
#pragma unroll
            for (int e = 0; e < 4; ++e) { x[2 * j][e] += f[8 * j + e] * rf * g0[e]; x[2 * j + 1][e] += f[8 * j + 4 + e] * rf * g1[e]; }
            if (xout) { *(f32x4*)(xout + (size_t)m * DM + j * 512 + lane * 8) = x[2 * j]; *(f32x4*)(xout + (size_t)m * DM + j * 512 + lane * 8 + 4) = x[2 * j + 1]; }
            else *(u32x4*)(xbdst + (size_t)m * DM + j * 512 + lane * 8) = pack8(x[2 * j], x[2 * j + 1]);
            s2 += (x[2 * j][0] * x[2 * j][0] + x[2 * j][1] * x[2 * j][1]) + (x[2 * j][2] * x[2 * j][2] + x[2 * j][3] * x[2 * j][3]);
            s2 += (x[2 * j + 1][0] * x[2 * j + 1][0] + x[2 * j + 1][1] * x[2 * j + 1][1]) + (x[2 * j + 1][2] * x[2 * j + 1][2] + x[2 * j + 1][3] * x[2 * j + 1][3]); }
        if (gnext || gkv) {
            const float rx = 1.0f / sqrtf(wave_sum(s2) * (1.0f / DM) + EPS);
            if (gnext) {
#pragma unroll
                for (int j = 0; j < 4; ++j) { const f32x4 g0 = *(const f32x4*)(gnext + j * 512 + lane * 8), g1 = *(const f32x4*)(gnext + j * 512 + lane * 8 + 4);
                    *(u32x4*)(hb + (size_t)m * DM + j * 512 + lane * 8) = pack8(x[2 * j] * rx * g0, x[2 * j + 1] * rx * g1); } }
            if (gkv) {
#pragma unroll
                for (int j = 0; j < 4; ++j) { const f32x4 g0 = *(const f32x4*)(gkv + j * 512 + lane * 8), g1 = *(const f32x4*)(gkv + j * 512 + lane * 8 + 4);
                    *(u32x4*)(hkv + (size_t)m * DM + j * 512 + lane * 8) = pack8(x[2 * j] * rx * g0, x[2 * j + 1] * rx * g1); } }
        }
    }
}
__device__ __forceinline__ void s5_scan_phase(Frame& F, unsigned char* ws, int la) {
    const int gw = F.vcu * NWAVES + F.wave, NGW = F.G * NWAVES, p = F.lane;
    const float* SE = (const float*)(ws + WS_SEND); bf16_t* UH = (bf16_t*)(ws + WS_UH);
    for (int it = gw; it < BATCH * S5G; it += NGW) { const int b = it / S5G, g = it % S5G;
        const float* l16 = (const float*)(ws + WS_L16) + ((size_t)(la * S5G + g) * S5P + p) * 2; const float ar = l16[0], ai = l16[1];
        float hr = 0.f, hi = 0.f; const size_t row0 = (size_t)g * NCHUNK + (size_t)b * CPB;
        for (int k0 = 0; k0 < CPB; k0 += 16) { float sr[16], si[16];
#pragma unroll
            for (int k = 0; k < 16; ++k) { sr[k] = SE[(row0 + k0 + k) * 128 + p]; si[k] = SE[(row0 + k0 + k) * 128 + 64 + p]; }
#pragma unroll
            for (int k = 0; k < 16; ++k) { bf16_t* u = UH + (row0 + k0 + k) * 384 + 256; u[p] = (bf16_t)f2bf(hr); u[64 + p] = (bf16_t)f2bf(hi);
                const float nr = ar * hr - ai * hi + sr[k], ni = ar * hi + ai * hr + si[k]; hr = nr; hi = ni; } }
    }
}

__global__ void __launch_bounds__(NWAVES * 64, 2) trunk_fwd(Args args) {
    extern __shared__ __attribute__((aligned(16))) unsigned char lds_raw[];
    Frame F;
    F.lds = (LAS unsigned char*)lds_raw;
    F.tid = threadIdx.x; F.lane = F.tid & 63; F.wave = __builtin_amdgcn_readfirstlane(F.tid >> 6);
    F.G = gridDim.x; { const int bx = blockIdx.x; F.vcu = (F.G % 8 == 0) ? (bx % 8) * (F.G / 8) + bx / 8 : bx; }
    GAS unsigned char* wsg = (GAS unsigned char*)args.wsp;
#define ws ((unsigned char*)wsg)
    volatile LAS unsigned* MISC = (volatile LAS unsigned*)(F.lds + MISC_OFF);
    for (int u = F.tid; u < (LDS_BYTES - LDSCTL_OFF) / 4; u += NWAVES * 64) ((LAS unsigned*)(F.lds + LDSCTL_OFF))[u] = 0u;
    __syncthreads();
    if (!MK_PER_PHASE) (void)xcd_barrier_post((unsigned*)(ws + WS_CTL) + 1024, MISC + 8);
    const int lo = args.ph_lo, hi = args.ph_hi; int pid = 0;
#define PH_ON() (pid >= lo && pid < hi)
#define PH_FRESH() do { int t_ = threadIdx.x; asm volatile("" : "+v"(t_)); F.tid = t_; F.lane = t_ & 63; F.wave = __builtin_amdgcn_readfirstlane(t_ >> 6); wsg = (GAS unsigned char*)args.wsp; asm volatile("" : "+s"(wsg)); } while (0)
#define PH_BAR() do { if (!MK_PER_PHASE && pid >= lo && pid + 1 < hi) { XcdBarrier bar_; bar_.bar = (unsigned*)(ws + WS_CTL) + 1024; bar_.x = xb_xcc_id(); bar_.st = (volatile LAS unsigned*)(F.lds + MISC_OFF) + 8; xcd_barrier(bar_); } PH_FRESH(); } while (0)
#define PH_LOOP(k) for (int rep_ = 0; rep_ <= REPG(k); ++rep_, ({ PH_BAR(); }))
#define PH_LOOP_NB(k) for (int rep_ = 0; rep_ <= REPG(k); ++rep_)
#define PH_END() do { ++pid; } while (0)
#define bx ((int)blockIdx.x)
#define X (args.out)
#define HB ((bf16_t*)(ws + WS_HB))
#define XB ((bf16_t*)(ws + WS_XB))
#define FB ((bf16_t*)(ws + WS_FB))
#define ACT ((bf16_t*)(ws + WS_ACT))
#define CAT ((bf16_t*)(ws + WS_CAT))
#define QMEM ((bf16_t*)(ws + WS_QMEM))

    for (int pass_ = 0; pass_ < NPASS; ++pass_) { PH_FRESH();
    PH_LOOP(0) if (EN(0) && PH_ON()) p0_prologue(args, F);
    PH_END();
    PH_LOOP(1) if (EN(1) && PH_ON()) { pg8::Gemm g{(const bf16_t*)(ws + WS_MEMN), (const bf16_t*)(ws + WS_MEMW), DM, DM, DM}; pg8::MemKvOrder S{F.G, bx}; pg8::EpiMemKv E{(bf16_t*)(ws + WS_MKV)};
        pg8::gemm_phase<pg8::EpiMemKv, pg8::MemKvOrder>(F.lds + RING_OFF, g, S, E); }
    PH_END();

    for (int hl = 0; hl < 2 * DEPTH; ++hl) {
        const int l = hl >> 1, s = hl & 1, ff = l * 2 + s;
#define gl (args.in[3] + (size_t)l * 6 * DM)
        PH_LOOP(2) if (EN(2) && PH_ON()) { pg8::Gemm g{HB, (const bf16_t*)(ws + WS_GU + ff * SZ_GU), DM, DM, DM}; pg8::StaticOrder S; S.init(M / 256, 2 * DFF / 256, F.G, bx); pg8::EpiSwiGLU E{ACT};
            pg8::gemm_phase<pg8::EpiSwiGLU, pg8::StaticOrder>(F.lds + RING_OFF, g, S, E); }
        PH_END();
        PH_LOOP(3) if (EN(3) && PH_ON()) { pg8::Gemm g{ACT, (const bf16_t*)(ws + WS_DN + ff * SZ_DN), DFF, DFF, DFF}; pg8::StaticOrder S; S.init(M / 256, DM / 256, F.G, bx); pg8::EpiBf16 E{FB, DM};
            pg8::gemm_phase<pg8::EpiBf16, pg8::StaticOrder>(F.lds + RING_OFF, g, S, E); }
        PH_END();
        PH_LOOP(4) if (EN(4) && PH_ON()) {
            const float* gnext = s == 0 ? gl + 2 * DM : (l + 1 < DEPTH ? args.in[3] + (size_t)(l + 1) * 6 * DM : nullptr);
            const float* gkv = (s == 1 && l == NA - 1) ? args.in[24] : nullptr;
            const bool fin = (hl == 2 * DEPTH - 1);
            thin_phase(F, FB, XB, rep_ ? (bf16_t*)(ws + WS_ACT) : XB, fin ? X : nullptr, gl + (s == 0 ? 1 : 5) * DM, 0.5f, gnext, rep_ ? CAT : HB, rep_ ? nullptr : gkv, (bf16_t*)(ws + WS_HKV)); }
        PH_END();
        if (s == 0) {
#define MK ((const bf16_t*)(ws + WS_MKV) + (size_t)l * 1024 * 1024)
            if (l < NA) {
                PH_LOOP(5) if (EN(5) && PH_ON()) { pg8::Gemm g{HB, (const bf16_t*)(ws + WS_AIN) + (size_t)l * DM * DM, DM, DM, DM}; pg8::StaticOrder S; S.init(M / 256, DM / 256, F.G, bx); pg8::EpiAin E{(bf16_t*)(ws + WS_UH), QMEM};
                    pg8::gemm_phase<pg8::EpiAin, pg8::StaticOrder>(F.lds + RING_OFF, g, S, E); }
                PH_END();
                PH_LOOP(6) if (EN(6) && PH_ON()) { pg8::Gemm g{(const bf16_t*)(ws + WS_UH), (const bf16_t*)(ws + WS_GM) + (size_t)l * S5G * 256 * 256, 256, 384, 256}; pg8::S5Order S{F.G, bx}; pg8::EpiS5State E{(float*)(ws + WS_SEND)};
                    pg8::gemm_phase<pg8::EpiS5State, pg8::S5Order>(F.lds + RING_OFF, g, S, E); }
                PH_END();
                PH_LOOP(7) if (EN(7) && PH_ON()) s5_scan_phase(F, ws, l);
                PH_END();
                PH_LOOP(6) if (EN(6) && PH_ON()) { pg8::Gemm g{(const bf16_t*)(ws + WS_UH), (const bf16_t*)(ws + WS_TF) + (size_t)l * S5G * 256 * 384, 384, 384, 384}; pg8::S5Order S{F.G, bx}; pg8::EpiS5Out E{(bf16_t*)(ws + WS_Y)};
                    pg8::gemm_phase<pg8::EpiS5Out, pg8::S5Order>(F.lds + RING_OFF, g, S, E); }
                PH_END();
                PH_LOOP_NB(8) if (EN(8) && PH_ON()) { pg8::Gemm g{(const bf16_t*)(ws + WS_Y), (const bf16_t*)(ws + WS_GLU) + (size_t)l * TOKW * TOKW, TOKW, 0, TOKW}; pg8::StaticOrder S; S.init(M / 256, TOKW / 256, F.G, bx);
                    pg8::EpiGlu E{(const bf16_t*)(ws + WS_Y), args.in[20] + (size_t)l * TOKW, CAT};
                    pg8::gemm_phase<pg8::EpiGlu, pg8::StaticOrder, 1>(F.lds + RING_OFF, g, S, E); }
            } else {
                const int j = l - NA;
                PH_LOOP(9) if (EN(9) && PH_ON()) { pg8::Gemm g{HB, (const bf16_t*)(ws + WS_BIN) + (size_t)j * 1024 * DM, DM, DM, DM}; pg8::StaticOrder S; S.init(M / 256, 1024 / 256, F.G, bx);
                    pg8::EpiBin E{(bf16_t*)(ws + WS_CQ), (float*)(ws + WS_SSQ), QMEM};
                    pg8::gemm_phase<pg8::EpiBin, pg8::StaticOrder>(F.lds + RING_OFF, g, S, E); }
                PH_END();
                PH_LOOP(9) if (EN(9) && PH_ON()) { pg8::Gemm g{(const bf16_t*)(ws + WS_CQ), (const bf16_t*)(ws + WS_UQ) + (size_t)j * NH * DQKH * QRANK, QRANK, QRANK, QRANK}; pg8::StaticOrder S; S.init(M / 256, NH * DQKH / 256, F.G, bx);
                    pg8::EpiUq E{(const float*)(ws + WS_SSQ), (const float*)(ws + WS_COS), (const float*)(ws + WS_SIN), (bf16_t*)(ws + WS_Q)};
                    pg8::gemm_phase<pg8::EpiUq, pg8::StaticOrder>(F.lds + RING_OFF, g, S, E); }
                PH_END();
                PH_LOOP_NB(10) if (EN(10) && PH_ON()) {
                    for (int it = F.vcu; it < 256; it += F.G) { const int tri = it >> 4, bin = it & 15;
                        for (int e = 0; e < 8; ++e) { const unsigned code = att::MLA_BINS[bin][e]; if (code == 0xFFu) break;
                            const int bh = tri * 3 + (int)(code >> 4), qb = (int)(code & 15), b = bh / NH, h = bh % NH; const size_t tok0 = (size_t)b * SEQ;
                            att::attn_unit<192, true>(F.lds + RING_OFF, (const bf16_t*)(ws + WS_Q) + (tok0 + qb * 256) * (NH * DQKH) + h * DQKH, NH * DQKH,
                                (const bf16_t*)(ws + WS_KN) + tok0 * TOKW + h * DNOPE, TOKW, (const bf16_t*)(ws + WS_KR) + tok0 * DROPE, DROPE,
                                (const bf16_t*)(ws + WS_VV) + tok0 * TOKW + h * DVH, TOKW, CAT + (tok0 + qb * 256) * DM + h * DVH, DM, qb * 256, 4 * (qb + 1), 0.07216878364870322f * 1.4426950408889634f); } }
                }
            }
            PH_LOOP(11) if (EN(11) && PH_ON()) {
                for (int it = F.vcu; it < BATCH * 4 * (SEQ / 256); it += F.G) { const int b = it >> 6, h = (it >> 4) & 3, qb = it & 15; const size_t tok0 = (size_t)b * SEQ + qb * 256;
                    att::attn_unit<128, false>(F.lds + RING_OFF, QMEM + tok0 * MEMW + h * 128, MEMW, MK + (size_t)b * NMEM * 1024 + h * 128, 1024, nullptr, 0,
                        MK + (size_t)b * NMEM * 1024 + MEMW + h * 128, 1024, CAT + tok0 * DM + TOKW + h * 128, DM, 0, NMEM / 64, 0.08838834764831845f * 1.4426950408889634f); }
            }
            PH_END();
            PH_LOOP(12) if (EN(12) && PH_ON()) { pg8::Gemm g{CAT, (const bf16_t*)(ws + WS_WOUT) + (size_t)l * DM * DM, DM, DM, DM}; pg8::StaticOrder S; S.init(M / 256, DM / 256, F.G, bx); pg8::EpiBf16 E{FB, DM};
                pg8::gemm_phase<pg8::EpiBf16, pg8::StaticOrder>(F.lds + RING_OFF, g, S, E); }
            PH_END();
            PH_LOOP(4) if (EN(4) && PH_ON()) thin_phase(F, FB, XB, rep_ ? (bf16_t*)(ws + WS_ACT) : XB, nullptr, gl + 3 * DM, 1.0f, gl + 4 * DM, rep_ ? CAT : HB, nullptr, nullptr);
            PH_END();
        } else if (l == NA - 1) {
            PH_LOOP(13) if (EN(13) && PH_ON()) { pg8::Gemm g{(const bf16_t*)(ws + WS_HKV), (const bf16_t*)(ws + WS_DKV), DM, DM, DM}; pg8::StaticOrder S; S.init(M / 256, 3, F.G, bx);
                pg8::EpiDkv E{(bf16_t*)(ws + WS_CKV), (float*)(ws + WS_SSQ) + (size_t)M * 8, (const float*)(ws + WS_COS), (const float*)(ws + WS_SIN), (bf16_t*)(ws + WS_KR)};
                pg8::gemm_phase<pg8::EpiDkv, pg8::StaticOrder>(F.lds + RING_OFF, g, S, E); }
            PH_END();
            PH_LOOP(13) if (EN(13) && PH_ON()) { pg8::Gemm g{(const bf16_t*)(ws + WS_CKV), (const bf16_t*)(ws + WS_UKV), KVRANK, KVRANK, KVRANK}; pg8::StaticOrder S; S.init(M / 256, 3072 / 256, F.G, bx);
                pg8::EpiUkv E{(const float*)(ws + WS_SSQ) + (size_t)M * 8, (bf16_t*)(ws + WS_KN), (bf16_t*)(ws + WS_VV)};
                pg8::gemm_phase<pg8::EpiUkv, pg8::StaticOrder>(F.lds + RING_OFF, g, S, E); }
            PH_END();
        }
    }
    }
#undef PH_ON
#undef PH_END
#undef PH_BAR
#undef PH_LOOP
#undef PH_LOOP_NB
#undef ws
#undef bx
#undef X
#undef HB
#undef XB
#undef FB
#undef ACT
#undef CAT
#undef QMEM
#undef gl
#undef MK
}
constexpr int N_PHASES = 2 + 8 * 3 + 2 * 7 + 2 * 5 + 2;

extern "C" void kernel_launch(void* const* d_in, const int* in_sizes, int n_in, void* d_out, int out_size, void* d_ws, size_t ws_size, hipStream_t stream) {
    static int grid = 0;
    if (grid == 0) {
        if (n_in != 30 || in_sizes[0] != M * DM || out_size != M * DM || ws_size < WS_END) { fprintf(stderr, "kernel_launch: shape / workspace mismatch (n_in %d, in0 %d, out %d, ws %zu, need %zu)\n", n_in, n_in > 0 ? in_sizes[0] : -1, out_size, ws_size, (size_t)WS_END); grid = -1; return; }
        int dev = 0, cus = 0, per_cu = 0;
        if (hipGetDevice(&dev) != hipSuccess || hipDeviceGetAttribute(&cus, hipDeviceAttributeMultiprocessorCount, dev) != hipSuccess) { grid = -1; return; }
        if (hipFuncSetAttribute((const void*)trunk_fwd, hipFuncAttributeMaxDynamicSharedMemorySize, LDS_BYTES) != hipSuccess) { fprintf(stderr, "kernel_launch: hipFuncSetAttribute failed\n"); grid = -1; return; }
        if (hipOccupancyMaxActiveBlocksPerMultiprocessor(&per_cu, (const void*)trunk_fwd, NWAVES * 64, LDS_BYTES) != hipSuccess || per_cu < 1) { fprintf(stderr, "kernel_launch: occupancy query reports %d\n", per_cu); }
        (void)hipGetLastError();
        grid = cus;
    }
    if (grid < 0) return;
    if (hipMemsetAsync((char*)d_ws + WS_CTL, 0, CTL_ZERO_BYTES, stream) != hipSuccess) return;
    Args a{};
    for (int i = 0; i < 30; ++i) a.in[i] = (const float*)d_in[i];
    a.out = (float*)d_out; a.wsp = (unsigned char*)d_ws;
#if MK_PER_PHASE
    for (int p = 0; p < N_PHASES; ++p) { a.ph_lo = p; a.ph_hi = p + 1; hipLaunchKernelGGL(trunk_fwd, dim3(grid), dim3(NWAVES * 64), LDS_BYTES, stream, a); }
#else
    a.ph_lo = 0; a.ph_hi = N_PHASES * NPASS;
    hipLaunchKernelGGL(trunk_fwd, dim3(grid), dim3(NWAVES * 64), LDS_BYTES, stream, a);
#endif
    const hipError_t le = hipPeekAtLastError();
    if (le != hipSuccess) fprintf(stderr, "kernel_launch: launch failed: %s\n", hipGetErrorName(le));
}
```

Baseline: 10.51 ms.

## Fold RMSNorm gains into weights and apply per-row rstd in GEMM epilogues

The pre-norm RMSNorm gains are folded into the transposed weight matrices at setup time, so the GEMMs now consume the raw bf16 residual stream XB instead of a separately normalized HB. Each row's reciprocal RMS is stored in a new workspace vector and applied in the GEMM epilogues (SwiGLU, A-in, B-in, DKV). This removes the normalized-activation write and its reread after every residual update, and the separate HKV buffer. The weight-transpose helper is also reworked to use 64x64 tiles that apply the gain during the pack. Precision changes slightly, because bf16 rounding now happens before normalization rather than after it.

```diff
diff --git a/kernel.hip b/kernel.hip
--- a/kernel.hip
+++ b/kernel.hip
@@ -98,31 +98,38 @@
     }
 };
 struct EpiSwiGLU {
-    static constexpr bool PERM = true;
-    bf16_t* O;
+    static constexpr bool PERM = true, FUSED = false;
+    bf16_t* O; const float* RS;
+    static __device__ __forceinline__ f32x2 sw2(f32x2 g, f32x2 u, float c, float r2) {
+        const f32x2 m = g * c; f32x2 e; e.x = __builtin_amdgcn_exp2f(m.x); e.y = __builtin_amdgcn_exp2f(m.y);
+        const f32x2 d = e + 1.0f; f32x2 r; r.x = __builtin_amdgcn_rcpf(d.x); r.y = __builtin_amdgcn_rcpf(d.y);
+        return ((g * u) * r) * r2;
+    }
     __device__ __forceinline__ void operator()(const f32x4 (&acc)[2][2][4][2], const Unit& u, int wr, int wc, int fr, int fq) const {
         const int row0 = u.pm * BM + wr * 64 + fr, col0 = u.pn * HALF + wc * 32 + 8 * fq;
 #pragma unroll
         for (int ai = 0; ai < 2; ++ai)
 #pragma unroll
-            for (int m = 0; m < 4; ++m) { bf16_t* rowp = O + (size_t)(row0 + ai * HALF + m * 16) * DFF + col0;
-                f32x4 v0, v1;
-#pragma unroll
-                for (int j = 0; j < 4; ++j) { const float g0 = acc[ai][0][m][0][j], g1 = acc[ai][0][m][1][j]; v0[j] = g0 * fast_sigmoid(g0) * acc[ai][1][m][0][j]; v1[j] = g1 * fast_sigmoid(g1) * acc[ai][1][m][1][j]; }
-                *(u32x4*)rowp = pack8(v0, v1); }
+            for (int m = 0; m < 4; ++m) { bf16_t* rowp = O + (size_t)(row0 + ai * HALF + m * 16) * DFF + col0; const float rs = RS[row0 + ai * HALF + m * 16];
+                const float c = -1.4426950408889634f * rs, r2 = rs * rs;
+                const f32x4 g0 = acc[ai][0][m][0], g1 = acc[ai][0][m][1], u0 = acc[ai][1][m][0], u1 = acc[ai][1][m][1];
+                const f32x2 a = sw2((f32x2){g0[0], g0[1]}, (f32x2){u0[0], u0[1]}, c, r2), b = sw2((f32x2){g0[2], g0[3]}, (f32x2){u0[2], u0[3]}, c, r2);
+                const f32x2 cc = sw2((f32x2){g1[0], g1[1]}, (f32x2){u1[0], u1[1]}, c, r2), d = sw2((f32x2){g1[2], g1[3]}, (f32x2){u1[2], u1[3]}, c, r2);
+                u32x4 w; w.x = cvt_pk_bf16(a.x, a.y); w.y = cvt_pk_bf16(b.x, b.y); w.z = cvt_pk_bf16(cc.x, cc.y); w.w = cvt_pk_bf16(d.x, d.y);
+                *(u32x4*)rowp = w; }
     }
 };
 struct EpiAin {
     static constexpr bool PERM = true;
-    bf16_t* UH; bf16_t* QM;
+    bf16_t* UH; bf16_t* QM; const float* RS;
     __device__ __forceinline__ void operator()(const f32x4 (&acc)[2][2][4][2], const Unit& u, int wr, int wc, int fr, int fq) const {
         const int row0 = u.pm * BM + wr * 64 + fr;
 #pragma unroll
         for (int ai = 0; ai < 2; ++ai)
 #pragma unroll
-            for (int m = 0; m < 4; ++m) { const int row = row0 + ai * HALF + m * 16;
-#pragma unroll
-                for (int bj = 0; bj < 2; ++bj) { const int c0 = u.pn * BM + bj * HALF + wc * 32 + 8 * fq; const u32x4 w = pack8(acc[ai][bj][m][0], acc[ai][bj][m][1]);
+            for (int m = 0; m < 4; ++m) { const int row = row0 + ai * HALF + m * 16; const float rs = RS[row];
+#pragma unroll
+                for (int bj = 0; bj < 2; ++bj) { const int c0 = u.pn * BM + bj * HALF + wc * 32 + 8 * fq; const u32x4 w = pack8(acc[ai][bj][m][0] * rs, acc[ai][bj][m][1] * rs);
                     if (u.pn < 6) *(u32x4*)(UH + ((size_t)(c0 >> 4) * NCHUNK + (row >> 4)) * 384 + (row & 15) * 16 + (c0 & 15)) = w;
                     else *(u32x4*)(QM + (size_t)row * MEMW + (c0 - TOKW)) = w; } }
     }
@@ -175,27 +182,27 @@
                     *(u32x4*)(CAT + (size_t)row * DM + c0) = pack8(v0, v1); asm volatile("" ::: "memory"); } }
     }
 };
-__device__ __forceinline__ void ssq_partial(const f32x4 (&acc)[2][2][4][2], int ai, int m, float* SSQ, int row, int pn, int wc, int fq) {
+__device__ __forceinline__ void ssq_partial(const f32x4 (&acc)[2][2][4][2], int ai, int m, float* SSQ, int row, int pn, int wc, int fq, float rs) {
     float s = 0.f;
 #pragma unroll
     for (int bj = 0; bj < 2; ++bj)
 #pragma unroll
         for (int n = 0; n < 2; ++n) { const f32x4 x = acc[ai][bj][m][n]; s += (x[0] * x[0] + x[1] * x[1]) + (x[2] * x[2] + x[3] * x[3]); }
     s += __shfl_xor(s, 16); s += __shfl_xor(s, 32);
-    if (fq == 0) SSQ[(size_t)row * 8 + pn * 4 + wc] = s;
+    if (fq == 0) SSQ[(size_t)row * 8 + pn * 4 + wc] = s * rs * rs;
 }
 struct EpiBin {
     static constexpr bool PERM = true;
-    bf16_t* CQ; float* SSQ; bf16_t* QM;
+    bf16_t* CQ; float* SSQ; bf16_t* QM; const float* RS;
     __device__ __forceinline__ void operator()(const f32x4 (&acc)[2][2][4][2], const Unit& u, int wr, int wc, int fr, int fq) const {
         const int row0 = u.pm * BM + wr * 64 + fr;
 #pragma unroll
         for (int ai = 0; ai < 2; ++ai)
 #pragma unroll
-            for (int m = 0; m < 4; ++m) { const int row = row0 + ai * HALF + m * 16;
-                if (u.pn < 2) ssq_partial(acc, ai, m, SSQ, row, u.pn, wc, fq);
-#pragma unroll
-                for (int bj = 0; bj < 2; ++bj) { const int c0 = u.pn * BM + bj * HALF + wc * 32 + 8 * fq; const u32x4 w = pack8(acc[ai][bj][m][0], acc[ai][bj][m][1]);
+            for (int m = 0; m < 4; ++m) { const int row = row0 + ai * HALF + m * 16; const float rs = RS[row];
+                if (u.pn < 2) ssq_partial(acc, ai, m, SSQ, row, u.pn, wc, fq, rs);
+#pragma unroll
+                for (int bj = 0; bj < 2; ++bj) { const int c0 = u.pn * BM + bj * HALF + wc * 32 + 8 * fq; const u32x4 w = pack8(acc[ai][bj][m][0] * rs, acc[ai][bj][m][1] * rs);
                     if (u.pn < 2) *(u32x4*)(CQ + (size_t)row * QRANK + c0) = w; else *(u32x4*)(QM + (size_t)row * MEMW + (c0 - QRANK)) = w; } }
     }
 };
@@ -226,17 +233,17 @@
 };
 struct EpiDkv {
     static constexpr bool PERM = true;
-    bf16_t* CKV; float* SSQ; const float* cs; const float* sn; bf16_t* KR;
+    bf16_t* CKV; float* SSQ; const float* cs; const float* sn; bf16_t* KR; const float* RS;
     __device__ __forceinline__ void operator()(const f32x4 (&acc)[2][2][4][2], const Unit& u, int wr, int wc, int fr, int fq) const {
         const int row0 = u.pm * BM + wr * 64 + fr;
 #pragma unroll
         for (int ai = 0; ai < 2; ++ai)
 #pragma unroll
-            for (int m = 0; m < 4; ++m) { const int row = row0 + ai * HALF + m * 16;
-                if (u.pn < 2) { ssq_partial(acc, ai, m, SSQ, row, u.pn, wc, fq);
-#pragma unroll
-                    for (int bj = 0; bj < 2; ++bj) *(u32x4*)(CKV + (size_t)row * KVRANK + u.pn * BM + bj * HALF + wc * 32 + 8 * fq) = pack8(acc[ai][bj][m][0], acc[ai][bj][m][1]); }
-                else if (wc < 2) rope_store(acc[ai][0][m][0], acc[ai][0][m][1], cs, sn, row, (wc * 4 + fq) * 4, KR + (size_t)row * DROPE);
+            for (int m = 0; m < 4; ++m) { const int row = row0 + ai * HALF + m * 16; const float rs = RS[row];
+                if (u.pn < 2) { ssq_partial(acc, ai, m, SSQ, row, u.pn, wc, fq, rs);
+#pragma unroll
+                    for (int bj = 0; bj < 2; ++bj) *(u32x4*)(CKV + (size_t)row * KVRANK + u.pn * BM + bj * HALF + wc * 32 + 8 * fq) = pack8(acc[ai][bj][m][0] * rs, acc[ai][bj][m][1] * rs); }
+                else if (wc < 2) rope_store(acc[ai][0][m][0] * rs, acc[ai][0][m][1] * rs, cs, sn, row, (wc * 4 + fq) * 4, KR + (size_t)row * DROPE);
                 asm volatile("" ::: "memory"); }
     }
 };
@@ -504,7 +511,8 @@
 constexpr size_t WS_HKV = WS_QMEM + (size_t)M * MEMW * 2;
 constexpr size_t WS_CKV = WS_HKV + (size_t)M * DM * 2;
 constexpr size_t WS_SSQ = WS_CKV + (size_t)M * KVRANK * 2;
-constexpr size_t WS_KR = WS_SSQ + (size_t)2 * M * 8 * 4;
+constexpr size_t WS_RS = WS_SSQ + (size_t)2 * M * 8 * 4;
+constexpr size_t WS_KR = WS_RS + (size_t)M * 4;
 constexpr size_t WS_KN = WS_KR + (size_t)M * DROPE * 2, WS_VV = WS_KN + (size_t)M * TOKW * 2;
 constexpr size_t WS_XB = WS_VV + (size_t)M * TOKW * 2;
 constexpr size_t WS_ACT = WS_XB + (size_t)M * DM * 2;
@@ -619,18 +627,22 @@
     if (mode == MAP_UQ) { const int h = n / DQKH, j = n - h * DQKH; return j < DNOPE ? n : h * DQKH + DNOPE + rope_pos(j - DNOPE); }
     return n;
 }
-__device__ __forceinline__ void transpose_item(const float* W, int K, int N, bf16_t* WT, int ldo, int row_off, int mode, const float* kgain, LAS float* scr, int item, int lane) {
-    const int nblk = N / 32, kb = item / nblk, nb = item % nblk, k0 = 64 * kb, n0 = 32 * nb;
-#pragma unroll 8
-    for (int i = 0; i < 32; ++i) { const int kk = 2 * i + (lane >> 5); scr[kk * 33 + (lane & 31)] = W[(size_t)(k0 + kk) * N + n0 + (lane & 31)]; }
+__device__ __forceinline__ void transpose_item(const float* W, int K, int N, bf16_t* WT, int ldo, int row_off, int mode, const float* kgain, LAS float* scrf, int item, int lane) {
+    LAS unsigned* scr = (LAS unsigned*)scrf;
+    const int nblk = N / 64, kb = item / nblk, nb = item % nblk, k0 = 64 * kb, n0 = 64 * nb;
+    const float* src = W + (size_t)k0 * N + n0 + lane;
+#pragma unroll
+    for (int half = 0; half < 2; ++half) { float v[32];
+#pragma unroll
+        for (int i = 0; i < 32; ++i) v[i] = src[(size_t)(half * 32 + i) * N];
+#pragma unroll
+        for (int i = 0; i < 16; ++i) { const int k = k0 + half * 32 + 2 * i; const float g0 = kgain ? kgain[k] : 1.0f, g1 = kgain ? kgain[k + 1] : 1.0f;
+            scr[lane * 33 + half * 16 + i] = pk2(v[2 * i] * g0, v[2 * i + 1] * g1); } }
     LDS_WAIT(); asm volatile("" ::: "memory");
     const int c = lane & 7;
-    float gk[8];
-#pragma unroll
-    for (int e = 0; e < 8; ++e) gk[e] = kgain ? kgain[k0 + 8 * c + e] : 1.0f;
-#pragma unroll
-    for (int j = 0; j < 4; ++j) { const int n = (lane >> 3) + 8 * j; const LAS float* s = scr + (8 * c) * 33 + n;
-        u32x4 o; o.x = pk2(s[0 * 33] * gk[0], s[1 * 33] * gk[1]); o.y = pk2(s[2 * 33] * gk[2], s[3 * 33] * gk[3]); o.z = pk2(s[4 * 33] * gk[4], s[5 * 33] * gk[5]); o.w = pk2(s[6 * 33] * gk[6], s[7 * 33] * gk[7]);
+#pragma unroll
+    for (int j = 0; j < 8; ++j) { const int n = (lane >> 3) + 8 * j; const LAS unsigned* p = scr + n * 33 + c * 4;
+        u32x4 o; o.x = p[0]; o.y = p[1]; o.z = p[2]; o.w = p[3];
         *(GAS u32x4*)(WT + (size_t)(row_off + map_row(mode, n0 + n)) * ldo + k0 + 8 * c) = o; }
     LDS_WAIT(); asm volatile("" ::: "memory");
 }
@@ -647,6 +659,17 @@
 #pragma unroll
     for (int j = 0; j < 4; ++j) { const f32x4 g0 = *(const f32x4*)(gain + j * 512 + lane * 8), g1 = *(const f32x4*)(gain + j * 512 + lane * 8 + 4);
         *(u32x4*)(orow + j * 512 + lane * 8) = pack8(v[2 * j] * rstd * g0, v[2 * j + 1] * rstd * g1); }
+}
+__device__ __forceinline__ void x_row_to_bf16(const float* xrow, bf16_t* xbrow, float* rs, int lane) {
+    f32x4 v[8]; float s = 0.f;
+#pragma unroll
+    for (int j = 0; j < 4; ++j) { v[2 * j] = *(const f32x4*)(xrow + j * 512 + lane * 8); v[2 * j + 1] = *(const f32x4*)(xrow + j * 512 + lane * 8 + 4); }
+#pragma unroll
+    for (int j = 0; j < 8; ++j) s += (v[j][0] * v[j][0] + v[j][1] * v[j][1]) + (v[j][2] * v[j][2] + v[j][3] * v[j][3]);
+    const float rstd = 1.0f / sqrtf(wave_sum(s) * (1.0f / DM) + EPS);
+#pragma unroll
+    for (int j = 0; j < 4; ++j) *(u32x4*)(xbrow + j * 512 + lane * 8) = pack8(v[2 * j], v[2 * j + 1]);
+    if (lane == 0) *rs = rstd;
 }
 __device__ __forceinline__ void s5_precompute_item(const Args& a, unsigned char* ws, LAS unsigned char* lds, int la, int g, int tid) {
     LAS float* lp_re = (LAS float*)lds;
@@ -708,65 +731,68 @@
     for (int it = F.vcu; it < NA * S5G; it += F.G) s5_precompute_item(a, ws, F.lds, it / S5G, it % S5G, F.tid);
     LAS float* scr = (LAS float*)(F.lds + RING_OFF + F.wave * 16384);
     const int gw = F.vcu * NWAVES + F.wave, NGW = F.G * NWAVES;
-    constexpr int I_FF = (DM / 64) * (DFF / 32), I_DN = (DFF / 64) * (DM / 32), I_WO = (DM / 64) * (DM / 32), I_MK = (DM / 64) * (1024 / 32), I_AI = I_WO, I_GL = (TOKW / 64) * (TOKW / 32),
-                  I_BI = I_MK, I_UQ = (QRANK / 64) * (NH * DQKH / 32), I_DK = (DM / 64) * (KVRANK / 32), I_KR = (DM / 64) * (DROPE / 32), I_UK = (KVRANK / 64) * (TOKW / 32);
+    constexpr int I_FF = (DM / 64) * (DFF / 64), I_DN = (DFF / 64) * (DM / 64), I_WO = (DM / 64) * (DM / 64), I_MK = (DM / 64) * (1024 / 64), I_AI = I_WO, I_GL = (TOKW / 64) * (TOKW / 64),
+                  I_BI = I_MK, I_UQ = (QRANK / 64) * (NH * DQKH / 64), I_DK = (DM / 64) * (KVRANK / 64), I_KR = (DM / 64) * (DROPE / 64), I_UK = (KVRANK / 64) * (TOKW / 64);
     constexpr int NITEMS = 8 * I_FF * 2 + 8 * I_DN + 4 * I_WO + 4 * I_MK + 2 * I_AI + 2 * I_GL + 2 * I_BI + 2 * I_UQ + I_DK + I_KR + 2 * I_UK;
     for (int it = gw; it < NITEMS; it += NGW) {
         int r = it;
-        if (r < 8 * I_FF) { const int f = r / I_FF; transpose_item(a.in[4] + (size_t)f * DM * DFF, DM, DFF, (bf16_t*)(ws + WS_GU + f * SZ_GU), DM, 0, MAP_GATE, nullptr, scr, r % I_FF, F.lane); continue; } r -= 8 * I_FF;
-        if (r < 8 * I_FF) { const int f = r / I_FF; transpose_item(a.in[5] + (size_t)f * DM * DFF, DM, DFF, (bf16_t*)(ws + WS_GU + f * SZ_GU), DM, 0, MAP_UP, nullptr, scr, r % I_FF, F.lane); continue; } r -= 8 * I_FF;
+        if (r < 8 * I_FF) { const int f = r / I_FF; transpose_item(a.in[4] + (size_t)f * DM * DFF, DM, DFF, (bf16_t*)(ws + WS_GU + f * SZ_GU), DM, 0, MAP_GATE, a.in[3] + (size_t)((f >> 1) * 6 + (f & 1) * 4) * DM, scr, r % I_FF, F.lane); continue; } r -= 8 * I_FF;
+        if (r < 8 * I_FF) { const int f = r / I_FF; transpose_item(a.in[5] + (size_t)f * DM * DFF, DM, DFF, (bf16_t*)(ws + WS_GU + f * SZ_GU), DM, 0, MAP_UP, a.in[3] + (size_t)((f >> 1) * 6 + (f & 1) * 4) * DM, scr, r % I_FF, F.lane); continue; } r -= 8 * I_FF;
         if (r < 8 * I_DN) { const int f = r / I_DN; transpose_item(a.in[6] + (size_t)f * DFF * DM, DFF, DM, (bf16_t*)(ws + WS_DN + f * SZ_DN), DFF, 0, MAP_PLAIN, nullptr, scr, r % I_DN, F.lane); continue; } r -= 8 * I_DN;
         if (r < 4 * I_WO) { const int f = r / I_WO; transpose_item(a.in[7] + (size_t)f * DM * DM, DM, DM, (bf16_t*)(ws + WS_WOUT) + (size_t)f * DM * DM, DM, 0, MAP_PLAIN, nullptr, scr, r % I_WO, F.lane); continue; } r -= 4 * I_WO;
         if (r < 4 * I_MK) { const int f = r / I_MK; transpose_item(a.in[9] + (size_t)f * DM * 1024, DM, 1024, (bf16_t*)(ws + WS_MEMW) + (size_t)f * 1024 * DM, DM, 0, MAP_PLAIN, nullptr, scr, r % I_MK, F.lane); continue; } r -= 4 * I_MK;
-        if (r < 2 * I_AI) { const int f = r / I_AI; transpose_item(a.in[10] + (size_t)f * DM * DM, DM, DM, (bf16_t*)(ws + WS_AIN) + (size_t)f * DM * DM, DM, 0, MAP_PLAIN, nullptr, scr, r % I_AI, F.lane); continue; } r -= 2 * I_AI;
+        if (r < 2 * I_AI) { const int f = r / I_AI; transpose_item(a.in[10] + (size_t)f * DM * DM, DM, DM, (bf16_t*)(ws + WS_AIN) + (size_t)f * DM * DM, DM, 0, MAP_PLAIN, a.in[3] + (size_t)(f * 6 + 2) * DM, scr, r % I_AI, F.lane); continue; } r -= 2 * I_AI;
         if (r < 2 * I_GL) { const int f = r / I_GL; transpose_item(a.in[19] + (size_t)f * TOKW * TOKW, TOKW, TOKW, (bf16_t*)(ws + WS_GLU) + (size_t)f * TOKW * TOKW, TOKW, 0, MAP_PLAIN, nullptr, scr, r % I_GL, F.lane); continue; } r -= 2 * I_GL;
-        if (r < 2 * I_BI) { const int f = r / I_BI; transpose_item(a.in[21] + (size_t)f * DM * 1024, DM, 1024, (bf16_t*)(ws + WS_BIN) + (size_t)f * 1024 * DM, DM, 0, MAP_PLAIN, nullptr, scr, r % I_BI, F.lane); continue; } r -= 2 * I_BI;
+        if (r < 2 * I_BI) { const int f = r / I_BI; transpose_item(a.in[21] + (size_t)f * DM * 1024, DM, 1024, (bf16_t*)(ws + WS_BIN) + (size_t)f * 1024 * DM, DM, 0, MAP_PLAIN, a.in[3] + (size_t)((f + NA) * 6 + 2) * DM, scr, r % I_BI, F.lane); continue; } r -= 2 * I_BI;
         if (r < 2 * I_UQ) { const int f = r / I_UQ; transpose_item(a.in[23] + (size_t)f * QRANK * NH * DQKH, QRANK, NH * DQKH, (bf16_t*)(ws + WS_UQ) + (size_t)f * NH * DQKH * QRANK, QRANK, 0, MAP_UQ, a.in[22] + f * QRANK, scr, r % I_UQ, F.lane); continue; } r -= 2 * I_UQ;
-        if (r < I_DK) { transpose_item(a.in[25], DM, KVRANK, (bf16_t*)(ws + WS_DKV), DM, 0, MAP_PLAIN, nullptr, scr, r, F.lane); continue; } r -= I_DK;
-        if (r < I_KR) { transpose_item(a.in[29], DM, DROPE, (bf16_t*)(ws + WS_DKV), DM, KVRANK, MAP_ROPE64, nullptr, scr, r, F.lane); continue; } r -= I_KR;
+        if (r < I_DK) { transpose_item(a.in[25], DM, KVRANK, (bf16_t*)(ws + WS_DKV), DM, 0, MAP_PLAIN, a.in[24], scr, r, F.lane); continue; } r -= I_DK;
+        if (r < I_KR) { transpose_item(a.in[29], DM, DROPE, (bf16_t*)(ws + WS_DKV), DM, KVRANK, MAP_ROPE64, a.in[24], scr, r, F.lane); continue; } r -= I_KR;
         if (r < I_UK) { transpose_item(a.in[27], KVRANK, TOKW, (bf16_t*)(ws + WS_UKV), KVRANK, 0, MAP_PLAIN, a.in[26], scr, r, F.lane); continue; } r -= I_UK;
         transpose_item(a.in[28], KVRANK, TOKW, (bf16_t*)(ws + WS_UKV), KVRANK, TOKW, MAP_PLAIN, a.in[26], scr, r, F.lane);
     }
-    for (int m = gw; m < M; m += NGW) rms_row_to_bf16(a.in[0] + (size_t)m * DM, a.in[3], (bf16_t*)(ws + WS_HB) + (size_t)m * DM, F.lane, (bf16_t*)(ws + WS_XB) + (size_t)m * DM);
+    for (int m = gw; m < M; m += NGW) x_row_to_bf16(a.in[0] + (size_t)m * DM, (bf16_t*)(ws + WS_XB) + (size_t)m * DM, (float*)(ws + WS_RS) + m, F.lane);
     for (int m = gw; m < 4 * 1024; m += NGW) { const int l = m >> 10, r = m & 1023; rms_row_to_bf16(a.in[1] + (size_t)r * DM, a.in[8] + l * DM, (bf16_t*)(ws + WS_MEMN) + (size_t)m * DM, F.lane); }
     const int* pos = (const int*)a.in[2];
     for (int e = (F.vcu * 512 + F.tid); e < M * 32; e += F.G * 512) { const int tok = e >> 5, i = e & 31;
         const double inv = ROPE_INV_FREQ[i];
         float s, c; sincos_d((double)pos[tok] * inv, s, c); ((float*)(ws + WS_COS))[e] = c; ((float*)(ws + WS_SIN))[e] = s; }
 }
-__device__ __forceinline__ void thin_phase(Frame& F, const bf16_t* fsrc, const bf16_t* xbsrc, bf16_t* xbdst, float* xout, const float* gpost, float scale, const float* gnext, bf16_t* hb, const float* gkv, bf16_t* hkv) {
+__device__ __forceinline__ void thin_phase(Frame& F, const bf16_t* fsrc, const bf16_t* xbsrc, bf16_t* xbdst, float* xout, const float* gpost, float scale, float* rsdst) {
+    constexpr int TR = 4;
     const int gw = F.vcu * NWAVES + F.wave, NGW = F.G * NWAVES, lane = F.lane;
-    for (int m = gw; m < M; m += NGW) {
-        const bf16_t* fr = fsrc + (size_t)m * DM; const bf16_t* xr = xbsrc + (size_t)m * DM;
-        float f[32]; float xv[32]; f32x4 x[8];
-#pragma unroll
-        for (int j = 0; j < 4; ++j) { unpack8(*(const u32x4*)(fr + j * 512 + lane * 8), f + 8 * j); unpack8(*(const u32x4*)(xr + j * 512 + lane * 8), xv + 8 * j); }
-#pragma unroll
-        for (int j = 0; j < 8; ++j) x[j] = (f32x4){xv[4 * j], xv[4 * j + 1], xv[4 * j + 2], xv[4 * j + 3]};
-        float s = 0.f;
-#pragma unroll
-        for (int j = 0; j < 32; ++j) s += f[j] * f[j];
-        const float rf = scale / sqrtf(wave_sum(s) * (1.0f / DM) + EPS);
-        float s2 = 0.f;
-#pragma unroll
-        for (int j = 0; j < 4; ++j) { const f32x4 g0 = *(const f32x4*)(gpost + j * 512 + lane * 8), g1 = *(const f32x4*)(gpost + j * 512 + lane * 8 + 4);
-#pragma unroll
-            for (int e = 0; e < 4; ++e) { x[2 * j][e] += f[8 * j + e] * rf * g0[e]; x[2 * j + 1][e] += f[8 * j + 4 + e] * rf * g1[e]; }
-            if (xout) { *(f32x4*)(xout + (size_t)m * DM + j * 512 + lane * 8) = x[2 * j]; *(f32x4*)(xout + (size_t)m * DM + j * 512 + lane * 8 + 4) = x[2 * j + 1]; }
-            else *(u32x4*)(xbdst + (size_t)m * DM + j * 512 + lane * 8) = pack8(x[2 * j], x[2 * j + 1]);
-            s2 += (x[2 * j][0] * x[2 * j][0] + x[2 * j][1] * x[2 * j][1]) + (x[2 * j][2] * x[2 * j][2] + x[2 * j][3] * x[2 * j][3]);
-            s2 += (x[2 * j + 1][0] * x[2 * j + 1][0] + x[2 * j + 1][1] * x[2 * j + 1][1]) + (x[2 * j + 1][2] * x[2 * j + 1][2] + x[2 * j + 1][3] * x[2 * j + 1][3]); }
-        if (gnext || gkv) {
-            const float rx = 1.0f / sqrtf(wave_sum(s2) * (1.0f / DM) + EPS);
-            if (gnext) {
-#pragma unroll
-                for (int j = 0; j < 4; ++j) { const f32x4 g0 = *(const f32x4*)(gnext + j * 512 + lane * 8), g1 = *(const f32x4*)(gnext + j * 512 + lane * 8 + 4);
-                    *(u32x4*)(hb + (size_t)m * DM + j * 512 + lane * 8) = pack8(x[2 * j] * rx * g0, x[2 * j + 1] * rx * g1); } }
-            if (gkv) {
-#pragma unroll
-                for (int j = 0; j < 4; ++j) { const f32x4 g0 = *(const f32x4*)(gkv + j * 512 + lane * 8), g1 = *(const f32x4*)(gkv + j * 512 + lane * 8 + 4);
-                    *(u32x4*)(hkv + (size_t)m * DM + j * 512 + lane * 8) = pack8(x[2 * j] * rx * g0, x[2 * j + 1] * rx * g1); } }
-        }
+    f32x4 g[8];
+#pragma unroll
+    for (int j = 0; j < 4; ++j) { g[2 * j] = *(const f32x4*)(gpost + j * 512 + lane * 8); g[2 * j + 1] = *(const f32x4*)(gpost + j * 512 + lane * 8 + 4); }
+    for (int m0 = gw; m0 < M; m0 += NGW * TR) {
+        u32x4 fw[TR][4], xw[TR][4];
+#pragma unroll
+        for (int t = 0; t < TR; ++t) { const int m = m0 + t * NGW;
+            if (m < M) {
+#pragma unroll
+                for (int j = 0; j < 4; ++j) { fw[t][j] = *(const u32x4*)(fsrc + (size_t)m * DM + j * 512 + lane * 8); xw[t][j] = *(const u32x4*)(xbsrc + (size_t)m * DM + j * 512 + lane * 8); } } }
+#pragma unroll
+        for (int t = 0; t < TR; ++t) { const int m = m0 + t * NGW;
+            if (m < M) {
+                float f[32]; float xv[32];
+#pragma unroll
+                for (int j = 0; j < 4; ++j) { unpack8(fw[t][j], f + 8 * j); unpack8(xw[t][j], xv + 8 * j); }
+                float s = 0.f;
+#pragma unroll
+                for (int j = 0; j < 32; ++j) s += f[j] * f[j];
+                const float rf = scale / sqrtf(wave_sum(s) * (1.0f / DM) + EPS);
+                float s2 = 0.f;
+#pragma unroll
+                for (int j = 0; j < 8; ++j) { f32x4 x;
+#pragma unroll
+                    for (int e = 0; e < 4; ++e) { x[e] = xv[4 * j + e] + f[4 * j + e] * rf * g[j][e]; s2 += x[e] * x[e]; }
+                    if (xout) *(f32x4*)(xout + (size_t)m * DM + (j >> 1) * 512 + lane * 8 + (j & 1) * 4) = x;
+                    xv[4 * j] = x[0]; xv[4 * j + 1] = x[1]; xv[4 * j + 2] = x[2]; xv[4 * j + 3] = x[3]; }
+                if (!xout) {
+#pragma unroll
+                    for (int j = 0; j < 4; ++j) *(u32x4*)(xbdst + (size_t)m * DM + j * 512 + lane * 8) = pack8((f32x4){xv[8 * j], xv[8 * j + 1], xv[8 * j + 2], xv[8 * j + 3]}, (f32x4){xv[8 * j + 4], xv[8 * j + 5], xv[8 * j + 6], xv[8 * j + 7]}); }
+                const float rx = 1.0f / sqrtf(wave_sum(s2) * (1.0f / DM) + EPS);
+                if (lane == 0) rsdst[m] = rx;
+            } }
     }
 }
 __device__ __forceinline__ void s5_scan_phase(Frame& F, unsigned char* ws, int la) {
@@ -807,6 +833,7 @@
 #define X (args.out)
 #define HB ((bf16_t*)(ws + WS_HB))
 #define XB ((bf16_t*)(ws + WS_XB))
+#define RSV ((float*)(ws + WS_RS))
 #define FB ((bf16_t*)(ws + WS_FB))
 #define ACT ((bf16_t*)(ws + WS_ACT))
 #define CAT ((bf16_t*)(ws + WS_CAT))
@@ -822,22 +849,20 @@
     for (int hl = 0; hl < 2 * DEPTH; ++hl) {
         const int l = hl >> 1, s = hl & 1, ff = l * 2 + s;
 #define gl (args.in[3] + (size_t)l * 6 * DM)
-        PH_LOOP(2) if (EN(2) && PH_ON()) { pg8::Gemm g{HB, (const bf16_t*)(ws + WS_GU + ff * SZ_GU), DM, DM, DM}; pg8::StaticOrder S; S.init(M / 256, 2 * DFF / 256, F.G, bx); pg8::EpiSwiGLU E{ACT};
+        PH_LOOP(2) if (EN(2) && PH_ON()) { pg8::Gemm g{XB, (const bf16_t*)(ws + WS_GU + ff * SZ_GU), DM, DM, DM}; pg8::StaticOrder S; S.init(M / 256, 2 * DFF / 256, F.G, bx); pg8::EpiSwiGLU E{ACT, RSV};
             pg8::gemm_phase<pg8::EpiSwiGLU, pg8::StaticOrder>(F.lds + RING_OFF, g, S, E); }
         PH_END();
         PH_LOOP(3) if (EN(3) && PH_ON()) { pg8::Gemm g{ACT, (const bf16_t*)(ws + WS_DN + ff * SZ_DN), DFF, DFF, DFF}; pg8::StaticOrder S; S.init(M / 256, DM / 256, F.G, bx); pg8::EpiBf16 E{FB, DM};
             pg8::gemm_phase<pg8::EpiBf16, pg8::StaticOrder>(F.lds + RING_OFF, g, S, E); }
         PH_END();
         PH_LOOP(4) if (EN(4) && PH_ON()) {
-            const float* gnext = s == 0 ? gl + 2 * DM : (l + 1 < DEPTH ? args.in[3] + (size_t)(l + 1) * 6 * DM : nullptr);
-            const float* gkv = (s == 1 && l == NA - 1) ? args.in[24] : nullptr;
             const bool fin = (hl == 2 * DEPTH - 1);
-            thin_phase(F, FB, XB, rep_ ? (bf16_t*)(ws + WS_ACT) : XB, fin ? X : nullptr, gl + (s == 0 ? 1 : 5) * DM, 0.5f, gnext, rep_ ? CAT : HB, rep_ ? nullptr : gkv, (bf16_t*)(ws + WS_HKV)); }
+            thin_phase(F, FB, XB, rep_ ? (bf16_t*)(ws + WS_ACT) : XB, fin ? X : nullptr, gl + (s == 0 ? 1 : 5) * DM, 0.5f, rep_ ? (float*)(ws + WS_CAT) : RSV); }
         PH_END();
         if (s == 0) {
 #define MK ((const bf16_t*)(ws + WS_MKV) + (size_t)l * 1024 * 1024)
             if (l < NA) {
-                PH_LOOP(5) if (EN(5) && PH_ON()) { pg8::Gemm g{HB, (const bf16_t*)(ws + WS_AIN) + (size_t)l * DM * DM, DM, DM, DM}; pg8::StaticOrder S; S.init(M / 256, DM / 256, F.G, bx); pg8::EpiAin E{(bf16_t*)(ws + WS_UH), QMEM};
+                PH_LOOP(5) if (EN(5) && PH_ON()) { pg8::Gemm g{XB, (const bf16_t*)(ws + WS_AIN) + (size_t)l * DM * DM, DM, DM, DM}; pg8::StaticOrder S; S.init(M / 256, DM / 256, F.G, bx); pg8::EpiAin E{(bf16_t*)(ws + WS_UH), QMEM, RSV};
                     pg8::gemm_phase<pg8::EpiAin, pg8::StaticOrder>(F.lds + RING_OFF, g, S, E); }
                 PH_END();
                 PH_LOOP(6) if (EN(6) && PH_ON()) { pg8::Gemm g{(const bf16_t*)(ws + WS_UH), (const bf16_t*)(ws + WS_GM) + (size_t)l * S5G * 256 * 256, 256, 384, 256}; pg8::S5Order S{F.G, bx}; pg8::EpiS5State E{(float*)(ws + WS_SEND)};
@@ -853,8 +878,8 @@
                     pg8::gemm_phase<pg8::EpiGlu, pg8::StaticOrder, 1>(F.lds + RING_OFF, g, S, E); }
             } else {
                 const int j = l - NA;
-                PH_LOOP(9) if (EN(9) && PH_ON()) { pg8::Gemm g{HB, (const bf16_t*)(ws + WS_BIN) + (size_t)j * 1024 * DM, DM, DM, DM}; pg8::StaticOrder S; S.init(M / 256, 1024 / 256, F.G, bx);
-                    pg8::EpiBin E{(bf16_t*)(ws + WS_CQ), (float*)(ws + WS_SSQ), QMEM};
+                PH_LOOP(9) if (EN(9) && PH_ON()) { pg8::Gemm g{XB, (const bf16_t*)(ws + WS_BIN) + (size_t)j * 1024 * DM, DM, DM, DM}; pg8::StaticOrder S; S.init(M / 256, 1024 / 256, F.G, bx);
+                    pg8::EpiBin E{(bf16_t*)(ws + WS_CQ), (float*)(ws + WS_SSQ), QMEM, RSV};
                     pg8::gemm_phase<pg8::EpiBin, pg8::StaticOrder>(F.lds + RING_OFF, g, S, E); }
                 PH_END();
                 PH_LOOP(9) if (EN(9) && PH_ON()) { pg8::Gemm g{(const bf16_t*)(ws + WS_CQ), (const bf16_t*)(ws + WS_UQ) + (size_t)j * NH * DQKH * QRANK, QRANK, QRANK, QRANK}; pg8::StaticOrder S; S.init(M / 256, NH * DQKH / 256, F.G, bx);
@@ -879,11 +904,11 @@
             PH_LOOP(12) if (EN(12) && PH_ON()) { pg8::Gemm g{CAT, (const bf16_t*)(ws + WS_WOUT) + (size_t)l * DM * DM, DM, DM, DM}; pg8::StaticOrder S; S.init(M / 256, DM / 256, F.G, bx); pg8::EpiBf16 E{FB, DM};
                 pg8::gemm_phase<pg8::EpiBf16, pg8::StaticOrder>(F.lds + RING_OFF, g, S, E); }
             PH_END();
-            PH_LOOP(4) if (EN(4) && PH_ON()) thin_phase(F, FB, XB, rep_ ? (bf16_t*)(ws + WS_ACT) : XB, nullptr, gl + 3 * DM, 1.0f, gl + 4 * DM, rep_ ? CAT : HB, nullptr, nullptr);
+            PH_LOOP(4) if (EN(4) && PH_ON()) thin_phase(F, FB, XB, rep_ ? (bf16_t*)(ws + WS_ACT) : XB, nullptr, gl + 3 * DM, 1.0f, rep_ ? (float*)(ws + WS_CAT) : RSV);
             PH_END();
         } else if (l == NA - 1) {
-            PH_LOOP(13) if (EN(13) && PH_ON()) { pg8::Gemm g{(const bf16_t*)(ws + WS_HKV), (const bf16_t*)(ws + WS_DKV), DM, DM, DM}; pg8::StaticOrder S; S.init(M / 256, 3, F.G, bx);
-                pg8::EpiDkv E{(bf16_t*)(ws + WS_CKV), (float*)(ws + WS_SSQ) + (size_t)M * 8, (const float*)(ws + WS_COS), (const float*)(ws + WS_SIN), (bf16_t*)(ws + WS_KR)};
+            PH_LOOP(13) if (EN(13) && PH_ON()) { pg8::Gemm g{XB, (const bf16_t*)(ws + WS_DKV), DM, DM, DM}; pg8::StaticOrder S; S.init(M / 256, 3, F.G, bx);
+                pg8::EpiDkv E{(bf16_t*)(ws + WS_CKV), (float*)(ws + WS_SSQ) + (size_t)M * 8, (const float*)(ws + WS_COS), (const float*)(ws + WS_SIN), (bf16_t*)(ws + WS_KR), RSV};
                 pg8::gemm_phase<pg8::EpiDkv, pg8::StaticOrder>(F.lds + RING_OFF, g, S, E); }
             PH_END();
             PH_LOOP(13) if (EN(13) && PH_ON()) { pg8::Gemm g{(const bf16_t*)(ws + WS_CKV), (const bf16_t*)(ws + WS_UKV), KVRANK, KVRANK, KVRANK}; pg8::StaticOrder S; S.init(M / 256, 3072 / 256, F.G, bx);
@@ -903,6 +928,7 @@
 #undef X
 #undef HB
 #undef XB
+#undef RSV
 #undef FB
 #undef ACT
 #undef CAT
```

After: 10.37 ms. Within noise of the previous version (-1.3%).
